# Optimization experiments

Measured on AMD Instinct MI355X. Metric: run time of the kernel, lower is better.

Reference implementation:

```python
"""Hybrid streaming encoder trunk: one inference step for two request groups sharing weights.

Each layer (DEPTH layers, identical structure, separate weights):
  adaLN(c) -> shift/scale/gate for two sub-layers
  mixing sub-layer: RMSNorm, modulate, ONE combined input projection D_MODEL -> D_IN whose columns are
    partitioned into  [pool channels (512) | sgu u (512) | sgu v (512)],
    mixer A: multi-scale causal average pooling (4 channel groups, trailing windows 2/4/8/16,
             cumulative-sum form) minus the token, per-group linear map, per-channel scale
    mixer B: gMLP spatial gating unit on 128-position chunks, 4 head groups, each with its own
             lower-triangular (diagonal included) 128x128 position-mixing matrix and bias
    outputs concatenated [A | B] -> ONE output projection -> gated residual add
  channel sub-layer: RMSNorm, modulate, squared-ReLU MLP (4*D_MODEL) -> gated residual add
Final RMSNorm.

Inputs:
  x_prompt   (BATCH, SEQ, D_MODEL)          first frames of new streams, positions 0..SEQ-1
  x_sample   (DEC_BATCH, DEC_SEQ, D_MODEL)  next frames, positions PAST_LEN..PAST_LEN+DEC_SEQ-1
  state_pool (DEPTH, DEC_BATCH, POOL_KEEP, POOL_WIDTH)  last 15 pooling-input rows per layer
  c_prompt   (BATCH, D_MODEL), c_sample (DEC_BATCH, D_MODEL)  conditioning vectors
  weights (leading DEPTH axis where per layer)
Output tuple:
  y_prompt             (BATCH, SEQ, D_MODEL)
  y_sample             (DEC_BATCH, DEC_SEQ, D_MODEL)
  state_pool_prompt    (DEPTH, BATCH, POOL_KEEP, POOL_WIDTH)      pooling rows left by the prompt
  state_pool_sample    (DEPTH, DEC_BATCH, POOL_KEEP, POOL_WIDTH)  updated pooling rows of the sample group
  state_sgu_v_sample   (DEPTH, DEC_BATCH, DEC_SEQ, SGU_WIDTH)     normalised v rows of the open 128-chunk
"""
import jax, jax.numpy as jnp
from jax import lax

D_MODEL = 1024
BATCH = 16
SEQ = 4096
DEPTH = 2
DEC_BATCH = 8
DEC_SEQ = 64
PAST_LEN = 4096

D_MIX = D_MODEL
POOL_WIDTH = D_MIX // 2
POOL_GROUPS = 4
POOL_GROUP_DIM = POOL_WIDTH // POOL_GROUPS
POOL_WINDOWS = (2, 4, 8, 16)
POOL_KEEP = max(POOL_WINDOWS) - 1
SGU_WIDTH = D_MIX - POOL_WIDTH
SGU_HEADS = 4
SGU_HEAD_DIM = SGU_WIDTH // SGU_HEADS
SGU_CHUNK = 128
D_IN = POOL_WIDTH + 2 * SGU_WIDTH
D_FF = 4 * D_MODEL
N_MOD = 6
EPS = 1e-6


def rms_norm(x, g):
    xf = x.astype(jnp.float32)
    y = xf * lax.rsqrt(jnp.mean(xf * xf, axis=-1, keepdims=True) + EPS)
    return (y * g.astype(jnp.float32)).astype(x.dtype)


def layer_norm(x, g, b):
    xf = x.astype(jnp.float32)
    mu = jnp.mean(xf, axis=-1, keepdims=True)
    var = jnp.mean(jnp.square(xf - mu), axis=-1, keepdims=True)
    y = (xf - mu) * lax.rsqrt(var + EPS)
    return (y * g.astype(jnp.float32) + b.astype(jnp.float32)).astype(x.dtype)


def pool_mixer(a, prev, pos0, w_pool, scale):
    """a: (B, L, POOL_WIDTH), prev: (B, POOL_KEEP, POOL_WIDTH) earlier pooling-input rows.
    Trailing mean over window w (count = frames available) minus the token, per-group linear, scale."""
    B, L, _ = a.shape
    xp = jnp.concatenate([prev.astype(a.dtype), a], axis=1)
    xf = xp.astype(jnp.float32)
    csum = jnp.concatenate([jnp.zeros((B, 1, POOL_WIDTH), jnp.float32),
                            jnp.cumsum(xf, axis=1)], axis=1)
    pos = pos0 + jnp.arange(L, dtype=jnp.int32)
    means = []
    for g, w in enumerate(POOL_WINDOWS):
        sl = slice(g * POOL_GROUP_DIM, (g + 1) * POOL_GROUP_DIM)
        hi = csum[:, POOL_KEEP + 1:, sl]
        lo = csum[:, POOL_KEEP + 1 - w:POOL_KEEP + 1 - w + L, sl]
        cnt = jnp.minimum(pos + 1, w).astype(jnp.float32)
        means.append((hi - lo) / cnt[None, :, None])
    pooled = jnp.concatenate(means, axis=-1)
    d = (pooled - a.astype(jnp.float32)).astype(a.dtype)
    d = d.reshape(B, L, POOL_GROUPS, POOL_GROUP_DIM)
    out = jnp.einsum('blgc,gcd->blgd', d, w_pool).reshape(B, L, POOL_WIDTH) * scale
    new_prev = xp[:, -POOL_KEEP:]
    return out, new_prev


def spatial_gating(u, v, w_s, b_s):
    """u, v: (B, L, SGU_WIDTH); chunks of SGU_CHUNK positions (or one open chunk of L < SGU_CHUNK).
    out = u * (tril(W_s) v + b) per head group."""
    B, L, _ = v.shape
    T = min(L, SGU_CHUNK)
    n = L // T
    mask = jnp.tril(jnp.ones((T, T), dtype=bool))
    w = jnp.where(mask[None], w_s[:, :T, :T], jnp.zeros((), w_s.dtype))
    vh = v.reshape(B, n, T, SGU_HEADS, SGU_HEAD_DIM)
    mixed = jnp.einsum('hts,bnshc->bnthc', w, vh) + b_s[:, :T].T[None, None, :, :, None]
    return u * mixed.reshape(B, L, SGU_WIDTH)


def trunk_layer(x, c, prev_pool, pos0, w_ada, b_ada, norm_mix_g, w_in, w_pool, pool_scale,
                v_norm_g, v_norm_b, w_spatial, b_spatial, w_out, norm_ffn_g, w_ff1, w_ff2):
    mod = jax.nn.silu(c) @ w_ada + b_ada
    sh1, sc1, g1, sh2, sc2, g2 = jnp.split(mod, N_MOD, axis=-1)
    h = rms_norm(x, norm_mix_g) * (1.0 + sc1[:, None]) + sh1[:, None]
    z = h @ w_in
    a = z[..., :POOL_WIDTH]
    u = jax.nn.gelu(z[..., POOL_WIDTH:POOL_WIDTH + SGU_WIDTH], approximate=False)
    v = layer_norm(jax.nn.gelu(z[..., POOL_WIDTH + SGU_WIDTH:], approximate=False), v_norm_g, v_norm_b)
    ya, new_prev = pool_mixer(a, prev_pool, pos0, w_pool, pool_scale)
    yb = spatial_gating(u, v, w_spatial, b_spatial)
    x = x + g1[:, None] * (jnp.concatenate([ya, yb], axis=-1) @ w_out)
    h2 = rms_norm(x, norm_ffn_g) * (1.0 + sc2[:, None]) + sh2[:, None]
    f = jnp.square(jax.nn.relu(h2 @ w_ff1)) @ w_ff2
    x = x + g2[:, None] * f
    return x, new_prev, v


def setup_inputs(seed: int = 0) -> dict:
    key = jax.random.key(seed)
    ks = jax.random.split(key, 20)
    f32 = jnp.float32
    nrm = lambda k, shape: jax.random.normal(k, shape, f32)
    return {
        "x_prompt": nrm(ks[0], (BATCH, SEQ, D_MODEL)),
        "x_sample": nrm(ks[1], (DEC_BATCH, DEC_SEQ, D_MODEL)),
        "state_pool": nrm(ks[2], (DEPTH, DEC_BATCH, POOL_KEEP, POOL_WIDTH)),
        "c_prompt": nrm(ks[3], (BATCH, D_MODEL)),
        "c_sample": nrm(ks[4], (DEC_BATCH, D_MODEL)),
        "w_ada": nrm(ks[5], (DEPTH, D_MODEL, N_MOD * D_MODEL)) * (0.5 * D_MODEL ** -0.5),
        "b_ada": nrm(ks[6], (DEPTH, N_MOD * D_MODEL)) * 0.02,
        "norm_mix_g": 1.0 + 0.05 * nrm(ks[7], (DEPTH, D_MODEL)),
        "w_in": nrm(ks[8], (DEPTH, D_MODEL, D_IN)) * D_MODEL ** -0.5,
        "w_pool": nrm(ks[9], (DEPTH, POOL_GROUPS, POOL_GROUP_DIM, POOL_GROUP_DIM)) * POOL_GROUP_DIM ** -0.5,
        "pool_scale": 1.0 + 0.1 * nrm(ks[10], (DEPTH, POOL_WIDTH)),
        "v_norm_g": 1.0 + 0.05 * nrm(ks[11], (DEPTH, SGU_WIDTH)),
        "v_norm_b": 0.02 * nrm(ks[12], (DEPTH, SGU_WIDTH)),
        "w_spatial": nrm(ks[13], (DEPTH, SGU_HEADS, SGU_CHUNK, SGU_CHUNK)) * SGU_CHUNK ** -0.5,
        "b_spatial": 1.0 + 0.1 * nrm(ks[14], (DEPTH, SGU_HEADS, SGU_CHUNK)),
        "w_out": nrm(ks[15], (DEPTH, D_MIX, D_MODEL)) * D_MIX ** -0.5,
        "norm_ffn_g": 1.0 + 0.05 * nrm(ks[16], (DEPTH, D_MODEL)),
        "w_ff1": nrm(ks[17], (DEPTH, D_MODEL, D_FF)) * D_MODEL ** -0.5,
        "w_ff2": nrm(ks[18], (DEPTH, D_FF, D_MODEL)) * D_FF ** -0.5,
        "final_norm_g": 1.0 + 0.05 * nrm(ks[19], (D_MODEL,)),
    }


def reference(x_prompt, x_sample, state_pool, c_prompt, c_sample, w_ada, b_ada, norm_mix_g, w_in,
              w_pool, pool_scale, v_norm_g, v_norm_b, w_spatial, b_spatial, w_out, norm_ffn_g,
              w_ff1, w_ff2, final_norm_g):
    xp, xs = x_prompt, x_sample
    pool_p, pool_s, v_s = [], [], []
    for l in range(DEPTH):
        lw = (w_ada[l], b_ada[l], norm_mix_g[l], w_in[l], w_pool[l], pool_scale[l], v_norm_g[l],
              v_norm_b[l], w_spatial[l], b_spatial[l], w_out[l], norm_ffn_g[l], w_ff1[l], w_ff2[l])
        prev0 = jnp.zeros((xp.shape[0], POOL_KEEP, POOL_WIDTH), xp.dtype)
        xp, np_p, _ = trunk_layer(xp, c_prompt, prev0, 0, *lw)
        xs, np_s, vs = trunk_layer(xs, c_sample, state_pool[l], PAST_LEN, *lw)
        pool_p.append(np_p)
        pool_s.append(np_s)
        v_s.append(vs)
    y_prompt = rms_norm(xp, final_norm_g)
    y_sample = rms_norm(xs, final_norm_g)
    state_pool_prompt = jnp.stack(pool_p, axis=0)
    state_pool_sample = jnp.stack(pool_s, axis=0)
    state_sgu_v_sample = jnp.stack(v_s, axis=0)
    return (y_prompt, y_sample, state_pool_prompt, state_pool_sample, state_sgu_v_sample)
```

## Files before the change

### kernel.hip

```cpp
#include <hip/hip_runtime.h>
#include <hip/hip_cooperative_groups.h>
#include <cstdio>
namespace cg = cooperative_groups;

#ifndef MK_SINGLE
#define MK_SINGLE 1
#endif

#define LAS __attribute__((address_space(3)))
typedef unsigned short bf16_t;
typedef short bf16x8 __attribute__((ext_vector_type(8)));
typedef short s16x4 __attribute__((ext_vector_type(4)));
typedef float f32x4 __attribute__((ext_vector_type(4)));
typedef float f32x2 __attribute__((ext_vector_type(2)));
typedef unsigned u32x4 __attribute__((ext_vector_type(4)));
typedef unsigned u32x2 __attribute__((ext_vector_type(2)));

constexpr int D = 1024, NBP = 16, SEQ = 4096, MP = NBP * SEQ, NBS = 8, DSEQ = 64, MS = NBS * DSEQ, MT = MP + MS;
constexpr int DIN = 1536, DFF = 4096, DEPTH = 2, NBT = NBP + NBS, PW = 512, SW = 512, NMOD = 6 * D;
constexpr float EPS = 1e-6f;
constexpr int NTHREADS = 512;
constexpr int LDX = D + 64, LDF = DFF + 64;

constexpr size_t WS_WIN_T = 0;
constexpr size_t WS_WOUT_T = WS_WIN_T + (size_t)DEPTH * DIN * LDX * 2;
constexpr size_t WS_W1_T = WS_WOUT_T + (size_t)DEPTH * D * LDX * 2;
constexpr size_t WS_W2_T = WS_W1_T + (size_t)DEPTH * DFF * LDX * 2;
constexpr size_t WS_WP_T = WS_W2_T + (size_t)DEPTH * D * LDF * 2;
constexpr size_t WS_WSP = WS_WP_T + (size_t)DEPTH * 4 * 128 * 128 * 2;
constexpr size_t WS_MOD = WS_WSP + (size_t)DEPTH * 4 * 128 * 128 * 2;
constexpr size_t WS_SHWIN = WS_MOD + (size_t)DEPTH * NBT * NMOD * 4;
constexpr size_t WS_SHW1 = WS_SHWIN + (size_t)DEPTH * NBT * DIN * 4;
constexpr size_t WS_SSQ1 = WS_SHW1 + (size_t)DEPTH * NBT * DFF * 4;
constexpr size_t WS_SSQ2 = WS_SSQ1 + (size_t)MT * 16 * 4;
constexpr size_t WS_STV = WS_SSQ2 + (size_t)MT * 16 * 4;
constexpr size_t WS_XG = WS_STV + (size_t)MT * 16 * 4;
constexpr size_t WS_F1 = WS_XG + (size_t)MT * LDX * 2;
constexpr size_t WS_A = WS_F1;
constexpr size_t WS_U = WS_A + (size_t)MT * PW * 2;
constexpr size_t WS_GV = WS_U + (size_t)MT * SW * 2;
constexpr size_t WS_CAT = WS_GV + (size_t)MT * SW * 2;
constexpr size_t WS_END = WS_F1 + (size_t)MT * LDF * 2;

constexpr size_t OUT_Y = 0;
constexpr size_t OUT_SPP = (size_t)MT * D;
constexpr size_t OUT_SPS = OUT_SPP + (size_t)DEPTH * NBP * 15 * PW;
constexpr size_t OUT_SV = OUT_SPS + (size_t)DEPTH * NBS * 15 * PW;

struct Params {
    const float* in[20];
    float* out;
    unsigned char* ws;
    int ph_lo, ph_hi;
};
enum { I_XP = 0, I_XS, I_SPOOL, I_CP, I_CS, I_WADA, I_BADA, I_GMIX, I_WIN, I_WPOOL, I_PSCALE, I_VG, I_VB, I_WSP, I_BSP, I_WOUT, I_GFFN, I_W1, I_W2, I_GFIN };

__device__ __forceinline__ unsigned cvt_pk_bf16(float lo, float hi) { unsigned r; asm volatile("v_cvt_pk_bf16_f32 %0, %1, %2" : "=v"(r) : "v"(lo), "v"(hi)); return r; }
__device__ __forceinline__ float bflo(unsigned w) { return __uint_as_float(w << 16); }
__device__ __forceinline__ float bfhi(unsigned w) { return __uint_as_float(w & 0xffff0000u); }
__device__ __forceinline__ int batch_of(int row) { return row < MP ? (row >> 12) : NBP + ((row - MP) >> 6); }
__device__ __forceinline__ f32x2 gelu_pk(f32x2 v) {
    const f32x2 av = __builtin_elementwise_abs(v), d = av * 0.2316418882f + 1.0f;
    f32x2 t; t.x = __builtin_amdgcn_rcpf(d.x); t.y = __builtin_amdgcn_rcpf(d.y);
    f32x2 q = t * 0.5307027145f + (-0.7265760135f); q = q * t + 0.7107068705f; q = q * t + (-0.142248368f); q = q * t + 0.127414796f; q = q * t;
    const f32x2 s = (v * v) * (-0.72134752044f);
    f32x2 e; e.x = __builtin_amdgcn_exp2f(s.x); e.y = __builtin_amdgcn_exp2f(s.y);
    const f32x2 m = v * (q * e), r = v - m;
    f32x2 o; o.x = v.x < 0.f ? m.x : r.x; o.y = v.y < 0.f ? m.y : r.y; return o;
}
__device__ __forceinline__ f32x4 gelu4(f32x4 v) { f32x2 a = gelu_pk((f32x2){v[0], v[1]}), b = gelu_pk((f32x2){v[2], v[3]}); return (f32x4){a.x, a.y, b.x, b.y}; }
__device__ __forceinline__ float wave_sum(float v) {
#pragma unroll
    for (int o = 32; o >= 1; o >>= 1) v += __shfl_xor(v, o);
    return v;
}
__device__ __forceinline__ float quad_row_sum(float v) { v += __shfl_xor(v, 16); v += __shfl_xor(v, 32); return v; }

namespace pg8 {
constexpr int BM = 256, BK = 64, HALF = 128, HTB = HALF * BK * 2, STAGE_BYTES = 8 * HTB, NXCD = 8, WGM = 8;
__device__ __forceinline__ int lds_byte(int r, int c) { const int st = (r >> 4) * 2 + (c >> 5), rr = r & 15, cc = c & 31, ob = rr * 64 + cc * 2; return st * 1024 + (ob ^ (((ob >> 9) & 1) << 5)); }
__device__ __forceinline__ void stage_rc(int b, int& R, int& C) { const int st = b / 1024, sb = b % 1024, swz = sb ^ (((sb >> 9) & 1) << 5); R = (st >> 1) * 16 + swz / 64; C = (st & 1) * 32 + (swz % 64) / 2; }
struct Unit { int pm, pn; };
struct Gemm { const bf16_t* A; const bf16_t* Bt; int M, N, K, lda, ldb; };
struct StaticOrder {
    int nM, nN, nwg, G, c;
    __device__ void init(int M, int N, int G_, int c_) { nM = M / BM; nN = N / BM; nwg = nM * nN; G = G_; c = c_; }
    __device__ bool next(int i, Unit& u) const {
        const long L = (long)i * G + c; if (L >= nwg) return false;
        int wgid = (int)L; { const int q = nwg / NXCD, r = nwg % NXCD, xcd = wgid % NXCD, off = wgid / NXCD; wgid = (xcd < r ? xcd * (q + 1) : r * (q + 1) + (xcd - r) * q) + off; }
        const int nig = WGM * nN, gid = wgid / nig, fm = gid * WGM, gsz = (nM - fm) < WGM ? (nM - fm) : WGM;
        u.pm = fm + ((wgid % nig) % gsz); u.pn = (wgid % nig) / gsz; return true;
    }
};

template <class Epi>
__device__ __forceinline__ void gemm_phase(LAS unsigned char* lds, const Gemm g, const StaticOrder& S, const Epi& E) {
    int tid_ = threadIdx.x; asm volatile("" : "+v"(tid_));
    const int tid = tid_, wid = __builtin_amdgcn_readfirstlane(tid >> 6), lane = tid & 63, wr = wid >> 2, wc = wid & 3, fr = lane & 15, fq = lane >> 4;
    const int K = g.K, nt = K / BK;
    unsigned voffA[2], voffB[2];
#pragma unroll
    for (int i = 0; i < 2; ++i) { int R, C; stage_rc(tid * 16 + i * 8192, R, C); voffA[i] = (unsigned)(R * g.lda + C) * 2u; voffB[i] = (unsigned)(R * g.ldb + C) * 2u; }
    const size_t kstep = (size_t)(BK * 2);
    const size_t hstepA = (size_t)HALF * g.lda * 2, hstepB = (size_t)HALF * g.ldb * 2;
    const size_t tstepA = 2 * hstepA, tstepB = 2 * hstepB;
    const unsigned ldsw = (unsigned)wid * 1024u;
    const int aoff = lds_byte(wr * 64 + fr, fq * 8), boff = lds_byte(wc * 32 + fr, fq * 8);
#define PG8_SA(b, h) (((b) * 2 + (h)) * HTB)
#define PG8_SB(b, h) ((4 + (b) * 2 + (h)) * HTB)
#define PG8_STAGE(bufoff, gbase, voff) do { _Pragma("unroll") for (int _i = 0; _i < 2; ++_i) \
        __builtin_amdgcn_global_load_lds((const unsigned*)((const char*)(gbase) + (voff)[_i]), (LAS unsigned*)(lds + (bufoff) + ldsw + _i * 8192), 16, 0, 0); } while (0)
#define PG8_LDA(dst, b, h) do { _Pragma("unroll") for (int m = 0; m < 4; ++m) _Pragma("unroll") for (int k = 0; k < 2; ++k) dst[m][k] = *(const LAS bf16x8*)(lds + PG8_SA(b, h) + aoff + m * 2048 + k * 1024); } while (0)
#define PG8_LDB(dst, b, h) do { _Pragma("unroll") for (int n = 0; n < 2; ++n) _Pragma("unroll") for (int k = 0; k < 2; ++k) dst[n][k] = *(const LAS bf16x8*)(lds + PG8_SB(b, h) + boff + n * 2048 + k * 1024); } while (0)
#define PG8_MMA(ai, bj, At, Bt) do { __builtin_amdgcn_s_setprio(1); _Pragma("unroll") for (int m = 0; m < 4; ++m) _Pragma("unroll") for (int n = 0; n < 2; ++n) _Pragma("unroll") for (int k = 0; k < 2; ++k) \
        acc[ai][bj][m][n] = __builtin_amdgcn_mfma_f32_16x16x32_bf16(Bt[n][k], At[m][k], acc[ai][bj][m][n], 0, 0, 0); __builtin_amdgcn_s_setprio(0); } while (0)
#define PG8_WAIT_V(n) asm volatile("s_waitcnt vmcnt(" #n ")" ::: "memory")
#define PG8_WAIT_L(n) asm volatile("s_waitcnt lgkmcnt(" #n ")" ::: "memory")
#define PG8_BAR __builtin_amdgcn_s_barrier()
#define PG8_SCHED __builtin_amdgcn_sched_barrier(0)
    Unit cur, nxt; int ui = 0;
    if (!S.next(0, cur)) return;
    f32x4 acc[2][2][4][2];
#pragma unroll
    for (int a = 0; a < 2; ++a)
#pragma unroll
        for (int b = 0; b < 2; ++b)
#pragma unroll
            for (int m = 0; m < 4; ++m)
#pragma unroll
                for (int n = 0; n < 2; ++n) acc[a][b][m][n] = (f32x4){0.f, 0.f, 0.f, 0.f};
    bf16x8 At[4][2], B0[2][2], B1[2][2];
    const char* cA = (const char*)g.A + (size_t)cur.pm * tstepA; const char* cB = (const char*)g.Bt + (size_t)cur.pn * tstepB;
    PG8_STAGE(PG8_SB(0, 0), cB, voffB); PG8_STAGE(PG8_SA(0, 0), cA, voffA); PG8_STAGE(PG8_SB(0, 1), cB + hstepB, voffB); PG8_STAGE(PG8_SA(0, 1), cA + hstepA, voffA);
    if (wr == 1) PG8_BAR;
    PG8_WAIT_V(4); PG8_BAR;
    PG8_STAGE(PG8_SB(1, 0), cB + kstep, voffB); PG8_STAGE(PG8_SA(1, 0), cA + kstep, voffA); PG8_STAGE(PG8_SB(1, 1), cB + hstepB + kstep, voffB);
    PG8_WAIT_V(6); PG8_BAR;
    for (;;) {
        const bool has_next = S.next(ui + 1, nxt);
        const char* nA = has_next ? (const char*)g.A + (size_t)nxt.pm * tstepA : cA; const char* nB = has_next ? (const char*)g.Bt + (size_t)nxt.pn * tstepB : cB;
        for (int t = 0; t < nt; t += 2) {
            const bool last = (t == nt - 2);
            const char* a1 = cA + (size_t)(t + 1) * kstep;
            const char* a2 = last ? nA : cA + (size_t)(t + 2) * kstep; const char* b2 = last ? nB : cB + (size_t)(t + 2) * kstep;
            const char* a3 = a2 + kstep; const char* b3 = b2 + kstep;
            PG8_LDB(B0, 0, 0); PG8_SCHED; PG8_LDA(At, 0, 0); PG8_STAGE(PG8_SA(1, 1), a1 + hstepA, voffA);
            PG8_WAIT_L(8); PG8_BAR; PG8_WAIT_L(0); PG8_MMA(0, 0, At, B0); PG8_BAR; PG8_SCHED;
            PG8_LDB(B1, 0, 1); PG8_STAGE(PG8_SB(0, 0), b2, voffB);
            PG8_BAR; PG8_WAIT_L(0); PG8_MMA(0, 1, At, B1); PG8_BAR;
            PG8_LDA(At, 0, 1); PG8_STAGE(PG8_SA(0, 0), a2, voffA);
            PG8_BAR; PG8_WAIT_L(0); PG8_MMA(1, 0, At, B0); PG8_BAR; PG8_SCHED;
            PG8_STAGE(PG8_SB(0, 1), b2 + hstepB, voffB);
            PG8_WAIT_V(6); PG8_BAR; PG8_MMA(1, 1, At, B1); PG8_BAR;
            PG8_LDB(B0, 1, 0); PG8_SCHED; PG8_LDA(At, 1, 0); PG8_STAGE(PG8_SA(0, 1), a2 + hstepA, voffA);
            PG8_WAIT_L(8); PG8_BAR; PG8_WAIT_L(0); PG8_MMA(0, 0, At, B0); PG8_BAR; PG8_SCHED;
            PG8_LDB(B1, 1, 1); PG8_STAGE(PG8_SB(1, 0), b3, voffB);
            PG8_BAR; PG8_WAIT_L(0); PG8_MMA(0, 1, At, B1); PG8_BAR;
            PG8_LDA(At, 1, 1); PG8_STAGE(PG8_SA(1, 0), a3, voffA);
            PG8_BAR; PG8_WAIT_L(0); PG8_MMA(1, 0, At, B0); PG8_BAR; PG8_SCHED;
            PG8_STAGE(PG8_SB(1, 1), b3 + hstepB, voffB);
            PG8_WAIT_V(6); PG8_BAR; PG8_MMA(1, 1, At, B1); PG8_BAR;
        }
        E(acc, cur, wr, wc, fr, fq);
        if (!has_next) break;
#pragma unroll
        for (int a = 0; a < 2; ++a)
#pragma unroll
            for (int b = 0; b < 2; ++b)
#pragma unroll
                for (int m = 0; m < 4; ++m)
#pragma unroll
                    for (int n = 0; n < 2; ++n) acc[a][b][m][n] = (f32x4){0.f, 0.f, 0.f, 0.f};
        cur = nxt; cA = nA; cB = nB; ++ui;
    }
    PG8_WAIT_V(0);
    if (wr == 0) PG8_BAR;
    PG8_BAR;
#undef PG8_SA
#undef PG8_SB
#undef PG8_STAGE
#undef PG8_LDA
#undef PG8_LDB
#undef PG8_MMA
#undef PG8_WAIT_V
#undef PG8_WAIT_L
#undef PG8_BAR
#undef PG8_SCHED
}
}

typedef f32x4 AccT[2][2][4][2];

__device__ __forceinline__ f32x4 ldg4(const void* base, unsigned off) { return *(const f32x4*)((const char*)base + off); }
__device__ __forceinline__ void stg4(void* base, unsigned off, f32x4 v) { *(f32x4*)((char*)base + off) = v; }
__device__ __forceinline__ void stg2(void* base, unsigned off, u32x2 v) { *(u32x2*)((char*)base + off) = v; }
__device__ __forceinline__ void stf2(void* base, unsigned off, f32x2 v) { *(f32x2*)((char*)base + off) = v; }
__device__ __forceinline__ void stf1(void* base, unsigned off, float v) { *(float*)((char*)base + off) = v; }
__device__ __forceinline__ u32x2 pack4(f32x4 z) { u32x2 w; w.x = cvt_pk_bf16(z[0], z[1]); w.y = cvt_pk_bf16(z[2], z[3]); return w; }
constexpr unsigned CO[2][2] = {{0u, 16u}, {128u, 144u}};

struct EpiIn {
    const float* ssq1; const float* shw; bf16_t* A; bf16_t* U; bf16_t* GV; float* stv;
    __device__ __forceinline__ void operator()(const AccT& acc, const pg8::Unit& u, int wr, int wc, int fr, int fq) const {
        const int rowu = u.pm * 256 + wr * 64;
        const unsigned colb = (unsigned)(u.pn * 256 + wc * 32 + 4 * fq), rowb = (unsigned)(rowu + fr);
        bf16_t* const dbase = u.pn < 2 ? A : (u.pn < 4 ? U - 512 : GV - 1024);
#pragma unroll
        for (int ai = 0; ai < 2; ++ai) {
            const float* bias = shw + (size_t)batch_of(rowu + ai * 128) * DIN;
            f32x4 pp[4], bv[2][2];
#pragma unroll
            for (int m = 0; m < 4; ++m) pp[m] = ldg4(ssq1, ((rowb + ai * 128 + m * 16) * 16 + fq * 4) * 4);
#pragma unroll
            for (int bj = 0; bj < 2; ++bj)
#pragma unroll
                for (int n = 0; n < 2; ++n) bv[bj][n] = ldg4(bias, (colb + CO[bj][n]) * 4);
            float rstd[4], s1[4], s2[4];
#pragma unroll
            for (int m = 0; m < 4; ++m) { const f32x4 p = pp[m]; rstd[m] = rsqrtf(quad_row_sum((p[0] + p[1]) + (p[2] + p[3])) * (1.0f / D) + EPS); }
#pragma unroll
            for (int m = 0; m < 4; ++m) {
                const unsigned row = rowb + ai * 128 + m * 16;
                float t1 = 0.f, t2 = 0.f;
#pragma unroll
                for (int bj = 0; bj < 2; ++bj)
#pragma unroll
                    for (int n = 0; n < 2; ++n) {
                        f32x4 z = acc[ai][bj][m][n] * rstd[m] + bv[bj][n];
                        if (u.pn >= 2) z = gelu4(z);
                        if (u.pn >= 4) { t1 += (z[0] + z[1]) + (z[2] + z[3]); t2 += (z[0] * z[0] + z[1] * z[1]) + (z[2] * z[2] + z[3] * z[3]); }
                        stg2(dbase, (row * 512 + colb + CO[bj][n]) * 2, pack4(z));
                    }
                s1[m] = t1; s2[m] = t2;
            }
            if (u.pn >= 4) {
#pragma unroll
                for (int m = 0; m < 4; ++m) {
                    const float a = quad_row_sum(s1[m]), b = quad_row_sum(s2[m]);
                    if (fq == 0) stf2(stv, ((rowb + ai * 128 + m * 16) * 16 + ((u.pn - 4) * 4 + wc) * 2) * 4, (f32x2){a, b});
                }
            }
        }
    }
};
struct EpiRes {
    const float* xp; const float* xs; const float* xres_in;
    float* xres; const float* gate;
    const float* gnext; const float* scnext;
    bf16_t* XG; float* ssq;
    __device__ __forceinline__ void operator()(const AccT& acc, const pg8::Unit& u, int wr, int wc, int fr, int fq) const {
        const int rowu = u.pm * 256 + wr * 64;
        const unsigned colb = (unsigned)(u.pn * 256 + wc * 32 + 4 * fq), rowb = (unsigned)(rowu + fr);
        const float* const xin = xres_in ? xres_in : (u.pm >= MP / 256 ? xs - (size_t)MP * D : xp);
        float ssr[8];
        f32x4 gt[2][2], gm[2][2];
        f32x4 ring[3][2][2];
        int bcur = -1;
#define ER_LOADROW(r_, slot_) do { const unsigned ro_ = (rowb + ((r_) >> 2) * 128 + ((r_) & 3) * 16) * D + colb; \
            _Pragma("unroll") for (int bj = 0; bj < 2; ++bj) _Pragma("unroll") for (int n = 0; n < 2; ++n) ring[slot_][bj][n] = ldg4(xin, (ro_ + CO[bj][n]) * 4); } while (0)
#pragma unroll
        for (int r = 0; r < 8; ++r) {
            const int ai = r >> 2, m = r & 3; const unsigned row = rowb + ai * 128 + m * 16;
            if (r == 0 || r == 4) {
                const int b = batch_of(rowu + ai * 128);
                if (b != bcur) {
                    bcur = b;
#pragma unroll
                    for (int bj = 0; bj < 2; ++bj)
#pragma unroll
                        for (int n = 0; n < 2; ++n) {
                            const unsigned co = (colb + CO[bj][n]) * 4;
                            gt[bj][n] = ldg4(gate + (size_t)b * NMOD, co);
                            if (gnext) gm[bj][n] = ldg4(gnext, co) * (ldg4(scnext + (size_t)b * NMOD, co) + 1.0f);
                            else gm[bj][n] = (f32x4){0.f, 0.f, 0.f, 0.f};
                        }
                }
            }
            if (r == 0) { ER_LOADROW(0, 0); ER_LOADROW(1, 1); }
            if (r + 2 < 8) ER_LOADROW(r + 2, (r + 2) % 3);
            float ss = 0.f;
#pragma unroll
            for (int bj = 0; bj < 2; ++bj)
#pragma unroll
                for (int n = 0; n < 2; ++n) {
                    const unsigned eo = row * D + colb + CO[bj][n];
                    const f32x4 x1 = ring[r % 3][bj][n] + gt[bj][n] * acc[ai][bj][m][n];
                    stg4(xres, eo * 4, x1);
                    ss += (x1[0] * x1[0] + x1[1] * x1[1]) + (x1[2] * x1[2] + x1[3] * x1[3]);
                    if (gnext) stg2(XG, (row * LDX + colb + CO[bj][n]) * 2, pack4(x1 * gm[bj][n]));
                }
            ssr[r] = ss;
        }
#undef ER_LOADROW
#pragma unroll
        for (int r = 0; r < 8; ++r) { const float t = quad_row_sum(ssr[r]); if (fq == 0) stf1(ssq, ((rowb + (r >> 2) * 128 + (r & 3) * 16) * 16 + u.pn * 4 + wc) * 4, t); }
    }
};
struct EpiFf1 {
    const float* ssq2; const float* shw; bf16_t* F1;
    __device__ __forceinline__ void operator()(const AccT& acc, const pg8::Unit& u, int wr, int wc, int fr, int fq) const {
        const int rowu = u.pm * 256 + wr * 64;
        const unsigned colb = (unsigned)(u.pn * 256 + wc * 32 + 4 * fq), rowb = (unsigned)(rowu + fr);
#pragma unroll
        for (int ai = 0; ai < 2; ++ai) {
            const float* bias = shw + (size_t)batch_of(rowu + ai * 128) * DFF;
            f32x4 pp[4], bv[2][2];
#pragma unroll
            for (int m = 0; m < 4; ++m) pp[m] = ldg4(ssq2, ((rowb + ai * 128 + m * 16) * 16 + fq * 4) * 4);
#pragma unroll
            for (int bj = 0; bj < 2; ++bj)
#pragma unroll
                for (int n = 0; n < 2; ++n) bv[bj][n] = ldg4(bias, (colb + CO[bj][n]) * 4);
            float rstd[4];
#pragma unroll
            for (int m = 0; m < 4; ++m) { const f32x4 p = pp[m]; rstd[m] = rsqrtf(quad_row_sum((p[0] + p[1]) + (p[2] + p[3])) * (1.0f / D) + EPS); }
#pragma unroll
            for (int m = 0; m < 4; ++m) {
                const unsigned row = rowb + ai * 128 + m * 16;
#pragma unroll
                for (int bj = 0; bj < 2; ++bj)
#pragma unroll
                    for (int n = 0; n < 2; ++n) {
                        f32x4 z = acc[ai][bj][m][n] * rstd[m] + bv[bj][n];
                        z = __builtin_elementwise_max(z, (f32x4){0.f, 0.f, 0.f, 0.f}); z = z * z;
                        stg2(F1, (row * LDF + colb + CO[bj][n]) * 2, pack4(z));
                    }
            }
        }
    }
};

typedef const __attribute__((address_space(4))) Params* KArgs;
__device__ __forceinline__ KArgs kargs() { KArgs k = (KArgs)__builtin_amdgcn_kernarg_segment_ptr(); asm volatile("" : "+s"(k)); return k; }
struct Ctx {
    KArgs k;
    LAS unsigned char* lds; int tid, lane, wid, G, bx;
};

__device__ __forceinline__ void gemv24_unit(const Ctx& c, int mode, const float* vsrc, int vstride, const float* W, int ldw, int n0, const float* bias, float* out, int ldo) {
    LAS float* tbl = (LAS float*)c.lds;
    __syncthreads();
    for (int i = c.tid; i < NBT * D; i += NTHREADS) {
        const int b = i >> 10, k = i & 1023; float v;
        if (mode == 0) { const float x = b < NBP ? c.k->in[I_CP][b * D + k] : c.k->in[I_CS][(b - NBP) * D + k]; v = x / (1.0f + __expf(-x)); }
        else v = vsrc[(size_t)b * vstride + k];
        tbl[k * NBT + b] = v;
    }
    __syncthreads();
    const int ks = c.tid >> 6, j = c.tid & 63;
    float acc[NBT];
#pragma unroll
    for (int b = 0; b < NBT; ++b) acc[b] = 0.f;
    const float* wp = W + (size_t)(ks * 128) * ldw + n0 + j;
#pragma unroll 4
    for (int kk = 0; kk < 128; ++kk) {
        const float w = wp[(size_t)kk * ldw];
        const LAS f32x4* t4 = (const LAS f32x4*)(tbl + (ks * 128 + kk) * NBT);
#pragma unroll
        for (int q = 0; q < 6; ++q) { const f32x4 t = t4[q]; acc[4 * q + 0] += t[0] * w; acc[4 * q + 1] += t[1] * w; acc[4 * q + 2] += t[2] * w; acc[4 * q + 3] += t[3] * w; }
    }
    __syncthreads();
    LAS float* red = (LAS float*)c.lds;
#pragma unroll
    for (int b = 0; b < NBT; ++b) red[(ks * NBT + b) * 64 + j] = acc[b];
    __syncthreads();
    for (int o = c.tid; o < NBT * 64; o += NTHREADS) {
        const int b = o >> 6, jj = o & 63; float s = bias ? bias[n0 + jj] : 0.f;
#pragma unroll
        for (int q = 0; q < 8; ++q) s += red[(q * NBT + b) * 64 + jj];
        out[(size_t)b * ldo + n0 + jj] = s;
    }
}
__device__ __forceinline__ void transpose_unit(const Ctx& c, const float* W, int ldt, int N, int k0, int n0, bf16_t* Wt, const float* nscale) {
    LAS float* tile = (LAS float*)c.lds;
    __syncthreads();
    { const int r = c.tid >> 4, c4 = c.tid & 15;
#pragma unroll
      for (int i = 0; i < 2; ++i) { const int kk = r + 32 * i; const f32x4 v = *(const f32x4*)(W + (size_t)(k0 + kk) * N + n0 + c4 * 4);
          tile[kk * 65 + c4 * 4 + 0] = v[0]; tile[kk * 65 + c4 * 4 + 1] = v[1]; tile[kk * 65 + c4 * 4 + 2] = v[2]; tile[kk * 65 + c4 * 4 + 3] = v[3]; } }
    __syncthreads();
    { const int nn = c.tid >> 3, k8 = c.tid & 7; const float s = nscale ? nscale[n0 + nn] : 1.0f; float f[8];
#pragma unroll
      for (int j = 0; j < 8; ++j) f[j] = tile[(k8 * 8 + j) * 65 + nn] * s;
      u32x4 w; w.x = cvt_pk_bf16(f[0], f[1]); w.y = cvt_pk_bf16(f[2], f[3]); w.z = cvt_pk_bf16(f[4], f[5]); w.w = cvt_pk_bf16(f[6], f[7]);
      *(u32x4*)(Wt + (size_t)(n0 + nn) * ldt + k0 + k8 * 8) = w; }
}

constexpr int NU_MOD = DEPTH * (NMOD / 64);
constexpr int T_IN = 16 * 24, T_OUT = 16 * 16, T_F1 = 16 * 64, T_F2 = 64 * 16, T_LAYER = T_IN + T_OUT + T_F1 + T_F2;
constexpr int NU_TR = DEPTH * T_LAYER, NU_WP = DEPTH * 4 * 4, NU_WS = DEPTH * 4 * 4;
constexpr int NU_I0 = NU_MOD + NU_TR + NU_WP + NU_WS;
__device__ void phase_init0(const Ctx& c) {
    float* mod = (float*)(c.k->ws + WS_MOD);
    for (int u = c.bx; u < NU_I0; u += c.G) {
        if (u < NU_MOD) {
            const int l = u / (NMOD / 64), nb = u % (NMOD / 64);
            gemv24_unit(c, 0, nullptr, 0, c.k->in[I_WADA] + (size_t)l * D * NMOD, NMOD, nb * 64, c.k->in[I_BADA] + (size_t)l * NMOD, mod + (size_t)l * NBT * NMOD, NMOD);
        } else if (u < NU_MOD + NU_TR) {
            const int v = u - NU_MOD, l = v / T_LAYER; int r = v % T_LAYER;
            if (r < T_IN) transpose_unit(c, c.k->in[I_WIN] + (size_t)l * D * DIN, LDX, DIN, (r / 24) * 64, (r % 24) * 64, (bf16_t*)(c.k->ws + WS_WIN_T) + (size_t)l * DIN * LDX, nullptr);
            else if ((r -= T_IN) < T_OUT) transpose_unit(c, c.k->in[I_WOUT] + (size_t)l * D * D, LDX, D, (r / 16) * 64, (r % 16) * 64, (bf16_t*)(c.k->ws + WS_WOUT_T) + (size_t)l * D * LDX, nullptr);
            else if ((r -= T_OUT) < T_F1) transpose_unit(c, c.k->in[I_W1] + (size_t)l * D * DFF, LDX, DFF, (r / 64) * 64, (r % 64) * 64, (bf16_t*)(c.k->ws + WS_W1_T) + (size_t)l * DFF * LDX, nullptr);
            else { r -= T_F1; transpose_unit(c, c.k->in[I_W2] + (size_t)l * DFF * D, LDF, D, (r / 16) * 64, (r % 16) * 64, (bf16_t*)(c.k->ws + WS_W2_T) + (size_t)l * D * LDF, nullptr); }
        } else if (u < NU_MOD + NU_TR + NU_WP) {
            const int v = u - NU_MOD - NU_TR, lg = v >> 2, t = v & 3, l = lg >> 2, g = lg & 3;
            transpose_unit(c, c.k->in[I_WPOOL] + (size_t)lg * 128 * 128, 128, 128, (t >> 1) * 64, (t & 1) * 64, (bf16_t*)(c.k->ws + WS_WP_T) + (size_t)lg * 128 * 128, c.k->in[I_PSCALE] + l * PW + g * 128);
        } else {
            const int v = u - NU_MOD - NU_TR - NU_WP, lh = v >> 2, t = v & 3, t0 = (t >> 1) * 64, s0 = (t & 1) * 64;
            const int tt = t0 + (c.tid >> 3), s8 = s0 + (c.tid & 7) * 8;
            const float* src = c.k->in[I_WSP] + ((size_t)lh * 128 + tt) * 128 + s8;
            const f32x4 a = *(const f32x4*)src, b = *(const f32x4*)(src + 4);
            float f[8] = {a[0], a[1], a[2], a[3], b[0], b[1], b[2], b[3]};
#pragma unroll
            for (int j = 0; j < 8; ++j) if (s8 + j > tt) f[j] = 0.f;
            u32x4 w; w.x = cvt_pk_bf16(f[0], f[1]); w.y = cvt_pk_bf16(f[2], f[3]); w.z = cvt_pk_bf16(f[4], f[5]); w.w = cvt_pk_bf16(f[6], f[7]);
            *(u32x4*)((bf16_t*)(c.k->ws + WS_WSP) + ((size_t)lh * 128 + tt) * 128 + s8) = w;
        }
    }
}
constexpr int NU_SH_L = DIN / 64 + DFF / 64;
__device__ void phase_init1(const Ctx& c) {
    const float* mod = (const float*)(c.k->ws + WS_MOD);
    for (int u = c.bx; u < DEPTH * NU_SH_L; u += c.G) {
        const int l = u / NU_SH_L, r = u % NU_SH_L;
        const float* ml = mod + (size_t)l * NBT * NMOD;
        if (r < DIN / 64) gemv24_unit(c, 1, ml + 0 * D, NMOD, c.k->in[I_WIN] + (size_t)l * D * DIN, DIN, r * 64, nullptr, (float*)(c.k->ws + WS_SHWIN) + (size_t)l * NBT * DIN, DIN);
        else gemv24_unit(c, 1, ml + 3 * D, NMOD, c.k->in[I_W1] + (size_t)l * D * DFF, DFF, (r - DIN / 64) * 64, nullptr, (float*)(c.k->ws + WS_SHW1) + (size_t)l * NBT * DFF, DFF);
    }
    bf16_t* XG = (bf16_t*)(c.k->ws + WS_XG); float* ssq1 = (float*)(c.k->ws + WS_SSQ1);
    const float* gm = c.k->in[I_GMIX];
    for (int rg = c.bx; rg < MT / 8; rg += c.G) {
        const int row = rg * 8 + c.wid, b = batch_of(row);
        const float* xr = row < MP ? c.k->in[I_XP] + (size_t)row * D : c.k->in[I_XS] + (size_t)(row - MP) * D;
        const float* sc = mod + (size_t)b * NMOD + 1 * D;
        float ss = 0.f;
#pragma unroll
        for (int i = 0; i < 4; ++i) {
            const int k = i * 256 + c.lane * 4;
            const f32x4 x = *(const f32x4*)(xr + k), g = *(const f32x4*)(gm + k), s = *(const f32x4*)(sc + k);
            ss += (x[0] * x[0] + x[1] * x[1]) + (x[2] * x[2] + x[3] * x[3]);
            const f32x4 xg = x * (g * (s + 1.0f));
            u32x2 w; w.x = cvt_pk_bf16(xg[0], xg[1]); w.y = cvt_pk_bf16(xg[2], xg[3]);
            *(u32x2*)(XG + (size_t)row * LDX + k) = w;
        }
        ss = wave_sum(ss);
        if (c.lane < 16) ssq1[(size_t)row * 16 + c.lane] = c.lane == 0 ? ss : 0.f;
    }
}
constexpr int TP = 272;
__device__ __forceinline__ void unpack8(u32x4 v, float* f) { f[0] = bflo(v.x); f[1] = bfhi(v.x); f[2] = bflo(v.y); f[3] = bfhi(v.y); f[4] = bflo(v.z); f[5] = bfhi(v.z); f[6] = bflo(v.w); f[7] = bfhi(v.w); }
__device__ __forceinline__ u32x4 pack8(const float* f) { u32x4 w; w.x = cvt_pk_bf16(f[0], f[1]); w.y = cvt_pk_bf16(f[2], f[3]); w.z = cvt_pk_bf16(f[4], f[5]); w.w = cvt_pk_bf16(f[6], f[7]); return w; }
__device__ void phase_mixer(const Ctx& c, int l) {
    LAS unsigned char* tA = c.lds; LAS unsigned char* tB = c.lds + 128 * TP; LAS unsigned char* tX = c.lds + 256 * TP;
    unsigned char* ws = c.k->ws; float* outp = c.k->out;
    const bf16_t* Ab = (const bf16_t*)(ws + WS_A); const bf16_t* Ub = (const bf16_t*)(ws + WS_U); const bf16_t* GVb = (const bf16_t*)(ws + WS_GV);
    bf16_t* CAT = (bf16_t*)(ws + WS_CAT); const float* stv = (const float*)(ws + WS_STV);
    const bf16_t* WpT = (const bf16_t*)(ws + WS_WP_T) + (size_t)l * 4 * 128 * 128;
    const bf16_t* Wsp = (const bf16_t*)(ws + WS_WSP) + (size_t)l * 4 * 128 * 128;
    const int lane = c.lane, wid = c.wid, i15 = lane & 15, kq = lane >> 4, c8 = c.tid & 15, r0 = c.tid >> 4;
    constexpr int NCH = MP / 128 + NBS;
    for (int u = c.bx; u < NCH * 8; u += c.G) {
        const int ct = u >> 3, j = u & 7;
        const bool samp = ct >= MP / 128;
        const int sb = ct - MP / 128;
        const int row0 = samp ? MP + sb * DSEQ : ct * 128, nrows = samp ? DSEQ : 128, bm = samp ? NBP + sb : (ct >> 5), tseq0 = samp ? SEQ : (ct & 31) * 128;
        const int ntb = nrows >> 4;
        bf16_t* const cbase = CAT + (size_t)row0 * LDX + (j < 4 ? j * 128 : 512 + (j - 4) * 128) + 16 * wid + 4 * kq;
        __syncthreads();
        if (j < 4) {
            const int g = j, w = 2 << g;
            {
                u32x4 wv[4], xv[5];
#pragma unroll
                for (int i = 0; i < 4; ++i) wv[i] = *(const u32x4*)(WpT + ((size_t)g * 128 + r0 + 32 * i) * 128 + c8 * 8);
                const bf16_t* ap = Ab + (size_t)row0 * PW + g * 128 + c8 * 8;
#pragma unroll
                for (int i = 0; i < 5; ++i) {
                    const int rr = r0 + 32 * i, t = rr - 15;
                    xv[i] = (u32x4){0u, 0u, 0u, 0u};
                    if (rr < 143 && t < nrows) {
                        if (t >= 0 || (!samp && tseq0 > 0)) xv[i] = *(const u32x4*)(ap + (ptrdiff_t)t * PW);
                        else if (samp) { const float* sp = c.k->in[I_SPOOL] + (((size_t)l * NBS + sb) * 15 + rr) * PW + g * 128 + c8 * 8;
                            const f32x4 p0 = *(const f32x4*)sp, p1 = *(const f32x4*)(sp + 4);
                            xv[i].x = cvt_pk_bf16(p0[0], p0[1]); xv[i].y = cvt_pk_bf16(p0[2], p0[3]); xv[i].z = cvt_pk_bf16(p1[0], p1[1]); xv[i].w = cvt_pk_bf16(p1[2], p1[3]); }
                    }
                }
#pragma unroll
                for (int i = 0; i < 4; ++i) *(LAS u32x4*)(tB + (r0 + 32 * i) * TP + c8 * 16) = wv[i];
#pragma unroll
                for (int i = 0; i < 5; ++i) { const int rr = r0 + 32 * i; if (rr < 143) *(LAS u32x4*)(tX + rr * TP + c8 * 16) = xv[i]; }
            }
            __syncthreads();
#pragma unroll 1
            for (int i = 0; i < 4; ++i) {
                const int t = r0 + 32 * i;
                if (t < nrows) {
                    const LAS unsigned char* xp0 = tX + (t + 15) * TP + c8 * 16;
                    float a0[8], s[8], tmp[8];
                    unpack8(*(const LAS u32x4*)xp0, a0);
#pragma unroll
                    for (int k = 0; k < 8; ++k) s[k] = a0[k];
#pragma unroll 2
                    for (int jj = 1; jj < w; ++jj) { unpack8(*(const LAS u32x4*)(xp0 - jj * TP), tmp);
#pragma unroll
                        for (int k = 0; k < 8; ++k) s[k] += tmp[k]; }
                    const int pos1 = tseq0 + t + 1; const float inv = 1.0f / (float)(pos1 < w ? pos1 : w);
                    float dd[8];
#pragma unroll
                    for (int k = 0; k < 8; ++k) dd[k] = s[k] * inv - a0[k];
                    *(LAS u32x4*)(tA + t * TP + c8 * 16) = pack8(dd);
                    float* so = nullptr;
                    if (!samp && (ct & 31) == 31 && t >= 113) so = outp + OUT_SPP + (((size_t)l * NBP + bm) * 15 + (t - 113)) * PW + g * 128 + c8 * 8;
                    if (samp && t >= 49) so = outp + OUT_SPS + (((size_t)l * NBS + sb) * 15 + (t - 49)) * PW + g * 128 + c8 * 8;
                    if (so) { *(f32x4*)so = (f32x4){a0[0], a0[1], a0[2], a0[3]}; *(f32x4*)(so + 4) = (f32x4){a0[4], a0[5], a0[6], a0[7]}; }
                }
            }
            __syncthreads();
            f32x4 acc[8];
#pragma unroll
            for (int tb = 0; tb < 8; ++tb) acc[tb] = (f32x4){0.f, 0.f, 0.f, 0.f};
#pragma unroll
            for (int kk = 0; kk < 4; ++kk) {
                const bf16x8 bf = *(const LAS bf16x8*)(tB + (16 * wid + i15) * TP + kk * 64 + kq * 16);
#pragma unroll
                for (int tb = 0; tb < 8; ++tb) if (tb < ntb) {
                    const bf16x8 af = *(const LAS bf16x8*)(tA + (16 * tb + i15) * TP + kk * 64 + kq * 16);
                    acc[tb] = __builtin_amdgcn_mfma_f32_16x16x32_bf16(bf, af, acc[tb], 0, 0, 0); }
            }
#pragma unroll
            for (int tb = 0; tb < 8; ++tb) if (tb < ntb) *(u32x2*)(cbase + (size_t)(16 * tb + i15) * LDX) = pack4(acc[tb]);
        } else {
            const int h = j - 4;
            u32x2 uu[8]; float bsv[8];
            {
                u32x4 wv[4], gvv[4]; float sv[4];
#pragma unroll
                for (int i = 0; i < 4; ++i) wv[i] = *(const u32x4*)(Wsp + ((size_t)h * 128 + r0 + 32 * i) * 128 + c8 * 8);
#pragma unroll
                for (int i = 0; i < 4; ++i) {
                    const int sr = r0 + 32 * i; gvv[i] = (u32x4){0u, 0u, 0u, 0u}; sv[i] = 0.f;
                    if (sr < nrows) { const int row = row0 + sr; gvv[i] = *(const u32x4*)(GVb + (size_t)row * SW + h * 128 + c8 * 8); sv[i] = stv[(size_t)row * 16 + c8]; }
                }
                const float* vg = c.k->in[I_VG] + l * SW + h * 128 + c8 * 8; const float* vb = c.k->in[I_VB] + l * SW + h * 128 + c8 * 8;
                const f32x4 g0 = *(const f32x4*)vg, g1 = *(const f32x4*)(vg + 4), b0 = *(const f32x4*)vb, b1 = *(const f32x4*)(vb + 4);
#pragma unroll
                for (int tb = 0; tb < 8; ++tb) { uu[tb] = (u32x2){0u, 0u}; bsv[tb] = 0.f;
                    if (tb < ntb) { uu[tb] = *(const u32x2*)(Ub + (size_t)(row0 + 16 * tb + i15) * SW + h * 128 + 16 * wid + 4 * kq);
                                    bsv[tb] = c.k->in[I_BSP][((size_t)l * 4 + h) * 128 + 16 * tb + i15]; } }
#pragma unroll
                for (int i = 0; i < 4; ++i) *(LAS u32x4*)(tA + (r0 + 32 * i) * TP + c8 * 16) = wv[i];
#pragma unroll
                for (int i = 0; i < 4; ++i) {
                    const int sr = r0 + 32 * i;
                    float sx = sv[i]; sx += __shfl_xor(sx, 2); sx += __shfl_xor(sx, 4); sx += __shfl_xor(sx, 8);
                    const float so_ = __shfl_xor(sx, 1);
                    const float sum = (c8 & 1) ? so_ : sx, sq = (c8 & 1) ? sx : so_;
                    u32x4 outv = (u32x4){0u, 0u, 0u, 0u};
                    if (sr < nrows) {
                        float gvf[8]; unpack8(gvv[i], gvf);
                        const float mean = sum * (1.0f / SW); float var = sq * (1.0f / SW) - mean * mean; var = var < 0.f ? 0.f : var;
                        const float rstd = rsqrtf(var + EPS);
                        float vl[8];
#pragma unroll
                        for (int k = 0; k < 4; ++k) { vl[k] = (gvf[k] - mean) * rstd * g0[k] + b0[k]; vl[4 + k] = (gvf[4 + k] - mean) * rstd * g1[k] + b1[k]; }
                        if (samp) { float* so = outp + OUT_SV + (((size_t)l * NBS + sb) * DSEQ + sr) * SW + h * 128 + c8 * 8;
                            *(f32x4*)so = (f32x4){vl[0], vl[1], vl[2], vl[3]}; *(f32x4*)(so + 4) = (f32x4){vl[4], vl[5], vl[6], vl[7]}; }
                        outv = pack8(vl);
                    }
                    *(LAS u32x4*)(tB + sr * TP + c8 * 16) = outv;
                }
            }
            __syncthreads();
            f32x4 acc[8];
#pragma unroll
            for (int tb = 0; tb < 8; ++tb) acc[tb] = (f32x4){0.f, 0.f, 0.f, 0.f};
            const int q = i15 >> 2, p = lane & 3;
#pragma unroll
            for (int kk = 0; kk < 4; ++kk) {
                LAS unsigned char* vp = tB + (32 * kk + 8 * kq + q) * TP + (16 * wid + 4 * p) * 2;
                const s16x4 lo = __builtin_amdgcn_ds_read_tr16_b64_v4i16((LAS s16x4*)vp);
                const s16x4 hi = __builtin_amdgcn_ds_read_tr16_b64_v4i16((LAS s16x4*)(vp + 4 * TP));
                const bf16x8 vf = __builtin_shufflevector(lo, hi, 0, 1, 2, 3, 4, 5, 6, 7);
#pragma unroll
                for (int tb = 0; tb < 8; ++tb) if (tb >= 2 * kk && tb < ntb) {
                    const bf16x8 af = *(const LAS bf16x8*)(tA + (16 * tb + i15) * TP + kk * 64 + kq * 16);
                    acc[tb] = __builtin_amdgcn_mfma_f32_16x16x32_bf16(vf, af, acc[tb], 0, 0, 0); }
            }
#pragma unroll
            for (int tb = 0; tb < 8; ++tb) if (tb < ntb) {
                f32x4 o = acc[tb]; const u32x2 w2 = uu[tb]; const float bs = bsv[tb];
                o = (f32x4){bflo(w2.x) * (o[0] + bs), bfhi(w2.x) * (o[1] + bs), bflo(w2.y) * (o[2] + bs), bfhi(w2.y) * (o[3] + bs)};
                *(u32x2*)(cbase + (size_t)(16 * tb + i15) * LDX) = pack4(o);
            }
        }
    }
}
__device__ void phase_final(const Ctx& c) {
    const float* ssq1 = (const float*)(c.k->ws + WS_SSQ1); const float* gf = c.k->in[I_GFIN];
    for (int rg = c.bx; rg < MT / 8; rg += c.G) {
        const int row = rg * 8 + c.wid;
        float p = c.lane < 16 ? ssq1[(size_t)row * 16 + c.lane] : 0.f;
        p = wave_sum(p);
        const float rstd = rsqrtf(p * (1.0f / D) + EPS);
        float* xr = c.k->out + OUT_Y + (size_t)row * D;
#pragma unroll
        for (int i = 0; i < 4; ++i) { const int k = i * 256 + c.lane * 4; const f32x4 x = *(const f32x4*)(xr + k), g = *(const f32x4*)(gf + k); *(f32x4*)(xr + k) = x * rstd * g; }
    }
}

constexpr int NPHASE = 2 + 5 * DEPTH + 1;
__global__ void __launch_bounds__(NTHREADS, 2) mk_fwd(Params p) {
    __shared__ __attribute__((aligned(16))) unsigned char shm[pg8::STAGE_BYTES];
    cg::grid_group grid = cg::this_grid();
    Ctx c;
    c.k = kargs(); c.lds = (LAS unsigned char*)shm;
    c.tid = threadIdx.x; c.lane = c.tid & 63; c.wid = __builtin_amdgcn_readfirstlane(c.tid >> 6); c.G = gridDim.x; c.bx = blockIdx.x;
#ifndef PHMASK
#define PHMASK 0xffff
#endif
#define PHON(k) ((PHMASK >> (k)) & 1)
#ifndef DUPMASK
#define DUPMASK 0
#endif
#define DUPN(k) (((DUPMASK >> (k)) & 1) ? 2 : 1)
    for (int ph = p.ph_lo; ph < p.ph_hi; ++ph) {
        { int t_ = threadIdx.x; asm volatile("" : "+v"(t_)); c.tid = t_; c.lane = t_ & 63; c.wid = __builtin_amdgcn_readfirstlane(t_ >> 6); c.k = kargs(); }
        unsigned char* ws = c.k->ws;
        const float* mod = (const float*)(ws + WS_MOD);
        if (ph == 0) { for (int r_ = 0; r_ < DUPN(0); ++r_) phase_init0(c); }
        else if (ph == 1) { for (int r_ = 0; r_ < DUPN(1); ++r_) phase_init1(c); }
        else if (ph == NPHASE - 1) { if (PHON(7)) phase_final(c); }
        else {
            const int l = (ph - 2) / 5, s = (ph - 2) % 5;
            const float* modl = mod + (size_t)l * NBT * NMOD;
            pg8::StaticOrder S;
            if (s == 0 && PHON(2)) {
                pg8::Gemm g{(const bf16_t*)(ws + WS_XG), (const bf16_t*)(ws + WS_WIN_T) + (size_t)l * DIN * LDX, MT, DIN, D, LDX, LDX}; S.init(MT, DIN, c.G, c.bx);
                EpiIn E{(const float*)(ws + WS_SSQ1), (const float*)(ws + WS_SHWIN) + (size_t)l * NBT * DIN, (bf16_t*)(ws + WS_A), (bf16_t*)(ws + WS_U), (bf16_t*)(ws + WS_GV), (float*)(ws + WS_STV)};
                for (int r_ = 0; r_ < DUPN(2); ++r_) pg8::gemm_phase<EpiIn>(c.lds, g, S, E);
            } else if (s == 1 && PHON(3)) {
                for (int r_ = 0; r_ < DUPN(3); ++r_) phase_mixer(c, l);
            } else if (s == 2 && PHON(4)) {
                pg8::Gemm g{(const bf16_t*)(ws + WS_CAT), (const bf16_t*)(ws + WS_WOUT_T) + (size_t)l * D * LDX, MT, D, D, LDX, LDX}; S.init(MT, D, c.G, c.bx);
                EpiRes E{c.k->in[I_XP], c.k->in[I_XS], l == 0 ? nullptr : c.k->out + OUT_Y, c.k->out + OUT_Y, modl + 2 * D, c.k->in[I_GFFN] + l * D, modl + 4 * D, (bf16_t*)(ws + WS_XG), (float*)(ws + WS_SSQ2)};
                pg8::gemm_phase<EpiRes>(c.lds, g, S, E);
            } else if (s == 3 && PHON(5)) {
                pg8::Gemm g{(const bf16_t*)(ws + WS_XG), (const bf16_t*)(ws + WS_W1_T) + (size_t)l * DFF * LDX, MT, DFF, D, LDX, LDX}; S.init(MT, DFF, c.G, c.bx);
                EpiFf1 E{(const float*)(ws + WS_SSQ2), (const float*)(ws + WS_SHW1) + (size_t)l * NBT * DFF, (bf16_t*)(ws + WS_F1)};
                for (int r_ = 0; r_ < DUPN(5); ++r_) pg8::gemm_phase<EpiFf1>(c.lds, g, S, E);
            } else if (s == 4 && PHON(6)) {
                pg8::Gemm g{(const bf16_t*)(ws + WS_F1), (const bf16_t*)(ws + WS_W2_T) + (size_t)l * D * LDF, MT, D, DFF, LDF, LDF}; S.init(MT, D, c.G, c.bx);
                const bool more = (l + 1 < DEPTH);
                EpiRes E{c.k->in[I_XP], c.k->in[I_XS], c.k->out + OUT_Y, c.k->out + OUT_Y, modl + 5 * D, more ? c.k->in[I_GMIX] + (l + 1) * D : nullptr, mod + (size_t)(more ? l + 1 : l) * NBT * NMOD + 1 * D,
                         (bf16_t*)(ws + WS_XG), (float*)(ws + WS_SSQ1)};
                pg8::gemm_phase<EpiRes>(c.lds, g, S, E);
            }
        }
        if (ph + 1 < p.ph_hi) grid.sync();
    }
}

extern "C" void kernel_launch(void* const* d_in, const int* in_sizes, int n_in, void* d_out, int out_size, void* d_ws, size_t ws_size, hipStream_t stream) {
    static int grid_blocks = 0;
    if (!grid_blocks) {
        int dev = 0, cus = 0, per_cu = 0;
        hipGetDevice(&dev);
        hipDeviceGetAttribute(&cus, hipDeviceAttributeMultiprocessorCount, dev);
        hipOccupancyMaxActiveBlocksPerMultiprocessor(&per_cu, mk_fwd, NTHREADS, 0);
        if (per_cu < 1) per_cu = 1;
        if (per_cu > 1) per_cu = 1;
        grid_blocks = cus * per_cu;
        if (n_in != 20 || ws_size < WS_END) fprintf(stderr, "kernel_launch: unexpected n_in %d / ws_size %zu (need %zu)\n", n_in, ws_size, (size_t)WS_END);
    }
    Params p{};
    for (int i = 0; i < 20; ++i) p.in[i] = (const float*)d_in[i];
    p.out = (float*)d_out; p.ws = (unsigned char*)d_ws;
#if MK_SINGLE
    p.ph_lo = 0; p.ph_hi = NPHASE;
    { void* args[] = {&p};
      hipError_t e = hipLaunchCooperativeKernel((void*)mk_fwd, dim3(grid_blocks), dim3(NTHREADS), args, 0, stream);
      if (e != hipSuccess) fprintf(stderr, "cooperative launch failed: %s (grid %d)\n", hipGetErrorString(e), grid_blocks); }
#else
    for (int ph = 0; ph < NPHASE; ++ph) {
        p.ph_lo = ph; p.ph_hi = ph + 1;
        void* args[] = {&p};
        hipError_t e = hipLaunchCooperativeKernel((void*)mk_fwd, dim3(grid_blocks), dim3(NTHREADS), args, 0, stream);
        if (e != hipSuccess) { fprintf(stderr, "cooperative launch failed: %s (grid %d, phase %d)\n", hipGetErrorString(e), grid_blocks, ph); break; }
    }
#endif
}
```

Measured before the change: 4.663 ms.

## Split sample rows into dedicated small-tile GEMM and drop padded leading dimensions

```diff
diff --git a/kernel.hip b/kernel.hip
--- a/kernel.hip
+++ b/kernel.hip
@@ -20,13 +20,12 @@
 constexpr int DIN = 1536, DFF = 4096, DEPTH = 2, NBT = NBP + NBS, PW = 512, SW = 512, NMOD = 6 * D;
 constexpr float EPS = 1e-6f;
 constexpr int NTHREADS = 512;
-constexpr int LDX = D + 64, LDF = DFF + 64;
 
 constexpr size_t WS_WIN_T = 0;
-constexpr size_t WS_WOUT_T = WS_WIN_T + (size_t)DEPTH * DIN * LDX * 2;
-constexpr size_t WS_W1_T = WS_WOUT_T + (size_t)DEPTH * D * LDX * 2;
-constexpr size_t WS_W2_T = WS_W1_T + (size_t)DEPTH * DFF * LDX * 2;
-constexpr size_t WS_WP_T = WS_W2_T + (size_t)DEPTH * D * LDF * 2;
+constexpr size_t WS_WOUT_T = WS_WIN_T + (size_t)DEPTH * DIN * D * 2;
+constexpr size_t WS_W1_T = WS_WOUT_T + (size_t)DEPTH * D * D * 2;
+constexpr size_t WS_W2_T = WS_W1_T + (size_t)DEPTH * DFF * D * 2;
+constexpr size_t WS_WP_T = WS_W2_T + (size_t)DEPTH * DFF * D * 2;
 constexpr size_t WS_WSP = WS_WP_T + (size_t)DEPTH * 4 * 128 * 128 * 2;
 constexpr size_t WS_MOD = WS_WSP + (size_t)DEPTH * 4 * 128 * 128 * 2;
 constexpr size_t WS_SHWIN = WS_MOD + (size_t)DEPTH * NBT * NMOD * 4;
@@ -35,12 +34,12 @@
 constexpr size_t WS_SSQ2 = WS_SSQ1 + (size_t)MT * 16 * 4;
 constexpr size_t WS_STV = WS_SSQ2 + (size_t)MT * 16 * 4;
 constexpr size_t WS_XG = WS_STV + (size_t)MT * 16 * 4;
-constexpr size_t WS_F1 = WS_XG + (size_t)MT * LDX * 2;
+constexpr size_t WS_F1 = WS_XG + (size_t)MT * D * 2;
 constexpr size_t WS_A = WS_F1;
 constexpr size_t WS_U = WS_A + (size_t)MT * PW * 2;
 constexpr size_t WS_GV = WS_U + (size_t)MT * SW * 2;
 constexpr size_t WS_CAT = WS_GV + (size_t)MT * SW * 2;
-constexpr size_t WS_END = WS_F1 + (size_t)MT * LDF * 2;
+constexpr size_t WS_END = WS_F1 + (size_t)MT * DFF * 2;
 
 constexpr size_t OUT_Y = 0;
 constexpr size_t OUT_SPP = (size_t)MT * D;
@@ -81,7 +80,7 @@
 __device__ __forceinline__ int lds_byte(int r, int c) { const int st = (r >> 4) * 2 + (c >> 5), rr = r & 15, cc = c & 31, ob = rr * 64 + cc * 2; return st * 1024 + (ob ^ (((ob >> 9) & 1) << 5)); }
 __device__ __forceinline__ void stage_rc(int b, int& R, int& C) { const int st = b / 1024, sb = b % 1024, swz = sb ^ (((sb >> 9) & 1) << 5); R = (st >> 1) * 16 + swz / 64; C = (st & 1) * 32 + (swz % 64) / 2; }
 struct Unit { int pm, pn; };
-struct Gemm { const bf16_t* A; const bf16_t* Bt; int M, N, K, lda, ldb; };
+struct Gemm { const bf16_t* A; const bf16_t* Bt; int M, N, K; };
 struct StaticOrder {
     int nM, nN, nwg, G, c;
     __device__ void init(int M, int N, int G_, int c_) { nM = M / BM; nN = N / BM; nwg = nM * nN; G = G_; c = c_; }
@@ -100,10 +99,10 @@
     const int K = g.K, nt = K / BK;
     unsigned voffA[2], voffB[2];
 #pragma unroll
-    for (int i = 0; i < 2; ++i) { int R, C; stage_rc(tid * 16 + i * 8192, R, C); voffA[i] = (unsigned)(R * g.lda + C) * 2u; voffB[i] = (unsigned)(R * g.ldb + C) * 2u; }
+    for (int i = 0; i < 2; ++i) { int R, C; stage_rc(tid * 16 + i * 8192, R, C); voffA[i] = (unsigned)(R * K + C) * 2u; voffB[i] = (unsigned)(R * K + C) * 2u; }
     const size_t kstep = (size_t)(BK * 2);
-    const size_t hstepA = (size_t)HALF * g.lda * 2, hstepB = (size_t)HALF * g.ldb * 2;
-    const size_t tstepA = 2 * hstepA, tstepB = 2 * hstepB;
+    const size_t hstep = (size_t)HALF * K * 2;
+    const size_t tstep = 2 * hstep;
     const unsigned ldsw = (unsigned)wid * 1024u;
     const int aoff = lds_byte(wr * 64 + fr, fq * 8), boff = lds_byte(wc * 32 + fr, fq * 8);
 #define PG8_SA(b, h) (((b) * 2 + (h)) * HTB)
@@ -130,35 +129,35 @@
 #pragma unroll
                 for (int n = 0; n < 2; ++n) acc[a][b][m][n] = (f32x4){0.f, 0.f, 0.f, 0.f};
     bf16x8 At[4][2], B0[2][2], B1[2][2];
-    const char* cA = (const char*)g.A + (size_t)cur.pm * tstepA; const char* cB = (const char*)g.Bt + (size_t)cur.pn * tstepB;
-    PG8_STAGE(PG8_SB(0, 0), cB, voffB); PG8_STAGE(PG8_SA(0, 0), cA, voffA); PG8_STAGE(PG8_SB(0, 1), cB + hstepB, voffB); PG8_STAGE(PG8_SA(0, 1), cA + hstepA, voffA);
+    const char* cA = (const char*)g.A + (size_t)cur.pm * tstep; const char* cB = (const char*)g.Bt + (size_t)cur.pn * tstep;
+    PG8_STAGE(PG8_SB(0, 0), cB, voffB); PG8_STAGE(PG8_SA(0, 0), cA, voffA); PG8_STAGE(PG8_SB(0, 1), cB + hstep, voffB); PG8_STAGE(PG8_SA(0, 1), cA + hstep, voffA);
     if (wr == 1) PG8_BAR;
     PG8_WAIT_V(4); PG8_BAR;
-    PG8_STAGE(PG8_SB(1, 0), cB + kstep, voffB); PG8_STAGE(PG8_SA(1, 0), cA + kstep, voffA); PG8_STAGE(PG8_SB(1, 1), cB + hstepB + kstep, voffB);
+    PG8_STAGE(PG8_SB(1, 0), cB + kstep, voffB); PG8_STAGE(PG8_SA(1, 0), cA + kstep, voffA); PG8_STAGE(PG8_SB(1, 1), cB + hstep + kstep, voffB);
     PG8_WAIT_V(6); PG8_BAR;
     for (;;) {
         const bool has_next = S.next(ui + 1, nxt);
-        const char* nA = has_next ? (const char*)g.A + (size_t)nxt.pm * tstepA : cA; const char* nB = has_next ? (const char*)g.Bt + (size_t)nxt.pn * tstepB : cB;
+        const char* nA = has_next ? (const char*)g.A + (size_t)nxt.pm * tstep : cA; const char* nB = has_next ? (const char*)g.Bt + (size_t)nxt.pn * tstep : cB;
         for (int t = 0; t < nt; t += 2) {
             const bool last = (t == nt - 2);
             const char* a1 = cA + (size_t)(t + 1) * kstep;
             const char* a2 = last ? nA : cA + (size_t)(t + 2) * kstep; const char* b2 = last ? nB : cB + (size_t)(t + 2) * kstep;
             const char* a3 = a2 + kstep; const char* b3 = b2 + kstep;
-            PG8_LDB(B0, 0, 0); PG8_SCHED; PG8_LDA(At, 0, 0); PG8_STAGE(PG8_SA(1, 1), a1 + hstepA, voffA);
+            PG8_LDB(B0, 0, 0); PG8_SCHED; PG8_LDA(At, 0, 0); PG8_STAGE(PG8_SA(1, 1), a1 + hstep, voffA);
             PG8_WAIT_L(8); PG8_BAR; PG8_WAIT_L(0); PG8_MMA(0, 0, At, B0); PG8_BAR; PG8_SCHED;
             PG8_LDB(B1, 0, 1); PG8_STAGE(PG8_SB(0, 0), b2, voffB);
             PG8_BAR; PG8_WAIT_L(0); PG8_MMA(0, 1, At, B1); PG8_BAR;
             PG8_LDA(At, 0, 1); PG8_STAGE(PG8_SA(0, 0), a2, voffA);
             PG8_BAR; PG8_WAIT_L(0); PG8_MMA(1, 0, At, B0); PG8_BAR; PG8_SCHED;
-            PG8_STAGE(PG8_SB(0, 1), b2 + hstepB, voffB);
+            PG8_STAGE(PG8_SB(0, 1), b2 + hstep, voffB);
             PG8_WAIT_V(6); PG8_BAR; PG8_MMA(1, 1, At, B1); PG8_BAR;
-            PG8_LDB(B0, 1, 0); PG8_SCHED; PG8_LDA(At, 1, 0); PG8_STAGE(PG8_SA(0, 1), a2 + hstepA, voffA);
+            PG8_LDB(B0, 1, 0); PG8_SCHED; PG8_LDA(At, 1, 0); PG8_STAGE(PG8_SA(0, 1), a2 + hstep, voffA);
             PG8_WAIT_L(8); PG8_BAR; PG8_WAIT_L(0); PG8_MMA(0, 0, At, B0); PG8_BAR; PG8_SCHED;
             PG8_LDB(B1, 1, 1); PG8_STAGE(PG8_SB(1, 0), b3, voffB);
             PG8_BAR; PG8_WAIT_L(0); PG8_MMA(0, 1, At, B1); PG8_BAR;
             PG8_LDA(At, 1, 1); PG8_STAGE(PG8_SA(1, 0), a3, voffA);
             PG8_BAR; PG8_WAIT_L(0); PG8_MMA(1, 0, At, B0); PG8_BAR; PG8_SCHED;
-            PG8_STAGE(PG8_SB(1, 1), b3 + hstepB, voffB);
+            PG8_STAGE(PG8_SB(1, 1), b3 + hstep, voffB);
             PG8_WAIT_V(6); PG8_BAR; PG8_MMA(1, 1, At, B1); PG8_BAR;
         }
         E(acc, cur, wr, wc, fr, fq);
@@ -287,7 +286,7 @@
                     const f32x4 x1 = ring[r % 3][bj][n] + gt[bj][n] * acc[ai][bj][m][n];
                     stg4(xres, eo * 4, x1);
                     ss += (x1[0] * x1[0] + x1[1] * x1[1]) + (x1[2] * x1[2] + x1[3] * x1[3]);
-                    if (gnext) stg2(XG, (row * LDX + colb + CO[bj][n]) * 2, pack4(x1 * gm[bj][n]));
+                    if (gnext) stg2(XG, eo * 2, pack4(x1 * gm[bj][n]));
                 }
             ssr[r] = ss;
         }
@@ -323,7 +322,7 @@
                     for (int n = 0; n < 2; ++n) {
                         f32x4 z = acc[ai][bj][m][n] * rstd[m] + bv[bj][n];
                         z = __builtin_elementwise_max(z, (f32x4){0.f, 0.f, 0.f, 0.f}); z = z * z;
-                        stg2(F1, (row * LDF + colb + CO[bj][n]) * 2, pack4(z));
+                        stg2(F1, (row * DFF + colb + CO[bj][n]) * 2, pack4(z));
                     }
             }
         }
@@ -371,7 +370,7 @@
         out[(size_t)b * ldo + n0 + jj] = s;
     }
 }
-__device__ __forceinline__ void transpose_unit(const Ctx& c, const float* W, int ldt, int N, int k0, int n0, bf16_t* Wt, const float* nscale) {
+__device__ __forceinline__ void transpose_unit(const Ctx& c, const float* W, int K, int N, int k0, int n0, bf16_t* Wt, const float* nscale) {
     LAS float* tile = (LAS float*)c.lds;
     __syncthreads();
     { const int r = c.tid >> 4, c4 = c.tid & 15;
@@ -383,7 +382,7 @@
 #pragma unroll
       for (int j = 0; j < 8; ++j) f[j] = tile[(k8 * 8 + j) * 65 + nn] * s;
       u32x4 w; w.x = cvt_pk_bf16(f[0], f[1]); w.y = cvt_pk_bf16(f[2], f[3]); w.z = cvt_pk_bf16(f[4], f[5]); w.w = cvt_pk_bf16(f[6], f[7]);
-      *(u32x4*)(Wt + (size_t)(n0 + nn) * ldt + k0 + k8 * 8) = w; }
+      *(u32x4*)(Wt + (size_t)(n0 + nn) * K + k0 + k8 * 8) = w; }
 }
 
 constexpr int NU_MOD = DEPTH * (NMOD / 64);
@@ -398,10 +397,10 @@
             gemv24_unit(c, 0, nullptr, 0, c.k->in[I_WADA] + (size_t)l * D * NMOD, NMOD, nb * 64, c.k->in[I_BADA] + (size_t)l * NMOD, mod + (size_t)l * NBT * NMOD, NMOD);
         } else if (u < NU_MOD + NU_TR) {
             const int v = u - NU_MOD, l = v / T_LAYER; int r = v % T_LAYER;
-            if (r < T_IN) transpose_unit(c, c.k->in[I_WIN] + (size_t)l * D * DIN, LDX, DIN, (r / 24) * 64, (r % 24) * 64, (bf16_t*)(c.k->ws + WS_WIN_T) + (size_t)l * DIN * LDX, nullptr);
-            else if ((r -= T_IN) < T_OUT) transpose_unit(c, c.k->in[I_WOUT] + (size_t)l * D * D, LDX, D, (r / 16) * 64, (r % 16) * 64, (bf16_t*)(c.k->ws + WS_WOUT_T) + (size_t)l * D * LDX, nullptr);
-            else if ((r -= T_OUT) < T_F1) transpose_unit(c, c.k->in[I_W1] + (size_t)l * D * DFF, LDX, DFF, (r / 64) * 64, (r % 64) * 64, (bf16_t*)(c.k->ws + WS_W1_T) + (size_t)l * DFF * LDX, nullptr);
-            else { r -= T_F1; transpose_unit(c, c.k->in[I_W2] + (size_t)l * DFF * D, LDF, D, (r / 16) * 64, (r % 16) * 64, (bf16_t*)(c.k->ws + WS_W2_T) + (size_t)l * D * LDF, nullptr); }
+            if (r < T_IN) transpose_unit(c, c.k->in[I_WIN] + (size_t)l * D * DIN, D, DIN, (r / 24) * 64, (r % 24) * 64, (bf16_t*)(c.k->ws + WS_WIN_T) + (size_t)l * DIN * D, nullptr);
+            else if ((r -= T_IN) < T_OUT) transpose_unit(c, c.k->in[I_WOUT] + (size_t)l * D * D, D, D, (r / 16) * 64, (r % 16) * 64, (bf16_t*)(c.k->ws + WS_WOUT_T) + (size_t)l * D * D, nullptr);
+            else if ((r -= T_OUT) < T_F1) transpose_unit(c, c.k->in[I_W1] + (size_t)l * D * DFF, D, DFF, (r / 64) * 64, (r % 64) * 64, (bf16_t*)(c.k->ws + WS_W1_T) + (size_t)l * DFF * D, nullptr);
+            else { r -= T_F1; transpose_unit(c, c.k->in[I_W2] + (size_t)l * DFF * D, DFF, D, (r / 16) * 64, (r % 16) * 64, (bf16_t*)(c.k->ws + WS_W2_T) + (size_t)l * D * DFF, nullptr); }
         } else if (u < NU_MOD + NU_TR + NU_WP) {
             const int v = u - NU_MOD - NU_TR, lg = v >> 2, t = v & 3, l = lg >> 2, g = lg & 3;
             transpose_unit(c, c.k->in[I_WPOOL] + (size_t)lg * 128 * 128, 128, 128, (t >> 1) * 64, (t & 1) * 64, (bf16_t*)(c.k->ws + WS_WP_T) + (size_t)lg * 128 * 128, c.k->in[I_PSCALE] + l * PW + g * 128);
@@ -429,22 +428,26 @@
     }
     bf16_t* XG = (bf16_t*)(c.k->ws + WS_XG); float* ssq1 = (float*)(c.k->ws + WS_SSQ1);
     const float* gm = c.k->in[I_GMIX];
-    for (int rg = c.bx; rg < MT / 8; rg += c.G) {
-        const int row = rg * 8 + c.wid, b = batch_of(row);
-        const float* xr = row < MP ? c.k->in[I_XP] + (size_t)row * D : c.k->in[I_XS] + (size_t)(row - MP) * D;
+    for (int rg = c.bx; rg < MT / 32; rg += c.G) {
+        const int rowb = rg * 32 + c.wid * 4, b = batch_of(rowb);
         const float* sc = mod + (size_t)b * NMOD + 1 * D;
-        float ss = 0.f;
-#pragma unroll
-        for (int i = 0; i < 4; ++i) {
-            const int k = i * 256 + c.lane * 4;
-            const f32x4 x = *(const f32x4*)(xr + k), g = *(const f32x4*)(gm + k), s = *(const f32x4*)(sc + k);
-            ss += (x[0] * x[0] + x[1] * x[1]) + (x[2] * x[2] + x[3] * x[3]);
-            const f32x4 xg = x * (g * (s + 1.0f));
-            u32x2 w; w.x = cvt_pk_bf16(xg[0], xg[1]); w.y = cvt_pk_bf16(xg[2], xg[3]);
-            *(u32x2*)(XG + (size_t)row * LDX + k) = w;
-        }
-        ss = wave_sum(ss);
-        if (c.lane < 16) ssq1[(size_t)row * 16 + c.lane] = c.lane == 0 ? ss : 0.f;
+        f32x4 x[4][4], gmul[4];
+#pragma unroll
+        for (int r = 0; r < 4; ++r) { const int row = rowb + r;
+            const float* xr = row < MP ? c.k->in[I_XP] + (size_t)row * D : c.k->in[I_XS] + (size_t)(row - MP) * D;
+#pragma unroll
+            for (int i = 0; i < 4; ++i) x[r][i] = *(const f32x4*)(xr + i * 256 + c.lane * 4); }
+#pragma unroll
+        for (int i = 0; i < 4; ++i) { const int k = i * 256 + c.lane * 4; gmul[i] = *(const f32x4*)(gm + k) * (*(const f32x4*)(sc + k) + 1.0f); }
+#pragma unroll
+        for (int r = 0; r < 4; ++r) {
+            float ss = 0.f;
+#pragma unroll
+            for (int i = 0; i < 4; ++i) { const f32x4 v = x[r][i]; ss += (v[0] * v[0] + v[1] * v[1]) + (v[2] * v[2] + v[3] * v[3]);
+                *(u32x2*)(XG + (size_t)(rowb + r) * D + i * 256 + c.lane * 4) = pack4(v * gmul[i]); }
+            ss = wave_sum(ss);
+            if (c.lane < 16) ssq1[(size_t)(rowb + r) * 16 + c.lane] = c.lane == 0 ? ss : 0.f;
+        }
     }
 }
 constexpr int TP = 272;
@@ -465,7 +468,7 @@
         const int sb = ct - MP / 128;
         const int row0 = samp ? MP + sb * DSEQ : ct * 128, nrows = samp ? DSEQ : 128, bm = samp ? NBP + sb : (ct >> 5), tseq0 = samp ? SEQ : (ct & 31) * 128;
         const int ntb = nrows >> 4;
-        bf16_t* const cbase = CAT + (size_t)row0 * LDX + (j < 4 ? j * 128 : 512 + (j - 4) * 128) + 16 * wid + 4 * kq;
+        bf16_t* const cbase = CAT + (size_t)row0 * D + (j < 4 ? j * 128 : 512 + (j - 4) * 128) + 16 * wid + 4 * kq;
         __syncthreads();
         if (j < 4) {
             const int g = j, w = 2 << g;
@@ -528,7 +531,7 @@
                     acc[tb] = __builtin_amdgcn_mfma_f32_16x16x32_bf16(bf, af, acc[tb], 0, 0, 0); }
             }
 #pragma unroll
-            for (int tb = 0; tb < 8; ++tb) if (tb < ntb) *(u32x2*)(cbase + (size_t)(16 * tb + i15) * LDX) = pack4(acc[tb]);
+            for (int tb = 0; tb < 8; ++tb) if (tb < ntb) *(u32x2*)(cbase + (size_t)(16 * tb + i15) * D) = pack4(acc[tb]);
         } else {
             const int h = j - 4;
             u32x2 uu[8]; float bsv[8];
@@ -590,21 +593,163 @@
             for (int tb = 0; tb < 8; ++tb) if (tb < ntb) {
                 f32x4 o = acc[tb]; const u32x2 w2 = uu[tb]; const float bs = bsv[tb];
                 o = (f32x4){bflo(w2.x) * (o[0] + bs), bfhi(w2.x) * (o[1] + bs), bflo(w2.y) * (o[2] + bs), bfhi(w2.y) * (o[3] + bs)};
-                *(u32x2*)(cbase + (size_t)(16 * tb + i15) * LDX) = pack4(o);
-            }
-        }
-    }
-}
+                *(u32x2*)(cbase + (size_t)(16 * tb + i15) * D) = pack4(o);
+            }
+        }
+    }
+}
+template <class Epi>
+__device__ __forceinline__ void sample_gemm(const Ctx& c, const bf16_t* A, int lda, const bf16_t* Bt, int ldb, int N, int K, const Epi& E) {
+    LAS unsigned char* tA = c.lds; LAS unsigned char* tB = c.lds + 128 * TP; LAS float* red = (LAS float*)(c.lds + 256 * TP);
+    const int lane = c.lane, wid = c.wid, i15 = lane & 15, kq = lane >> 4, c8 = c.tid & 15, r0 = c.tid >> 4;
+    const int ntn = N >> 7, ntiles = NBS * ntn, nks = K >> 7;
+    for (int tile = c.bx; tile < ntiles; tile += c.G) {
+        const int sb = tile / ntn, n0 = (tile - sb * ntn) * 128;
+        const bf16_t* ap = A + (size_t)(MP + sb * DSEQ + r0) * lda + c8 * 8;
+        const bf16_t* bp = Bt + (size_t)(n0 + r0) * ldb + c8 * 8;
+        u32x4 ra[2], rb[4];
+#pragma unroll
+        for (int i = 0; i < 2; ++i) ra[i] = *(const u32x4*)(ap + (size_t)(32 * i) * lda);
+#pragma unroll
+        for (int i = 0; i < 4; ++i) rb[i] = *(const u32x4*)(bp + (size_t)(32 * i) * ldb);
+        f32x4 acc[4];
+#pragma unroll
+        for (int tb = 0; tb < 4; ++tb) acc[tb] = (f32x4){0.f, 0.f, 0.f, 0.f};
+#pragma unroll 1
+        for (int ks = 0; ks < nks; ++ks) {
+            __syncthreads();
+#pragma unroll
+            for (int i = 0; i < 2; ++i) *(LAS u32x4*)(tA + (r0 + 32 * i) * TP + c8 * 16) = ra[i];
+#pragma unroll
+            for (int i = 0; i < 4; ++i) *(LAS u32x4*)(tB + (r0 + 32 * i) * TP + c8 * 16) = rb[i];
+            __syncthreads();
+            if (ks + 1 < nks) {
+#pragma unroll
+                for (int i = 0; i < 2; ++i) ra[i] = *(const u32x4*)(ap + (size_t)(32 * i) * lda + (ks + 1) * 128);
+#pragma unroll
+                for (int i = 0; i < 4; ++i) rb[i] = *(const u32x4*)(bp + (size_t)(32 * i) * ldb + (ks + 1) * 128);
+            }
+#pragma unroll
+            for (int kk = 0; kk < 4; ++kk) {
+                const bf16x8 bf = *(const LAS bf16x8*)(tB + (16 * wid + i15) * TP + kk * 64 + kq * 16);
+#pragma unroll
+                for (int tb = 0; tb < 4; ++tb) {
+                    const bf16x8 af = *(const LAS bf16x8*)(tA + (16 * tb + i15) * TP + kk * 64 + kq * 16);
+                    acc[tb] = __builtin_amdgcn_mfma_f32_16x16x32_bf16(bf, af, acc[tb], 0, 0, 0); }
+            }
+        }
+        E(c, acc, sb, n0, red);
+    }
+    __syncthreads();
+}
+struct EpiInS {
+    const float* ssq1; const float* shw; bf16_t* A; bf16_t* U; bf16_t* GV; float* stv;
+    __device__ __forceinline__ void operator()(const Ctx& c, const f32x4 (&acc)[4], int sb, int n0, LAS float* red) const {
+        const int i15 = c.lane & 15, kq = c.lane >> 4;
+        const unsigned rowb = (unsigned)(MP + sb * DSEQ + i15), col = (unsigned)(n0 + 16 * c.wid + 4 * kq);
+        f32x4 pp[4];
+#pragma unroll
+        for (int tb = 0; tb < 4; ++tb) pp[tb] = ldg4(ssq1, ((rowb + 16 * tb) * 16 + kq * 4) * 4);
+        const f32x4 bv = ldg4(shw + (size_t)(NBP + sb) * DIN, col * 4);
+        bf16_t* const dbase = n0 < 512 ? A : (n0 < 1024 ? U - 512 : GV - 1024);
+        float s1[4], s2[4];
+#pragma unroll
+        for (int tb = 0; tb < 4; ++tb) {
+            const f32x4 p = pp[tb]; const float rstd = rsqrtf(quad_row_sum((p[0] + p[1]) + (p[2] + p[3])) * (1.0f / D) + EPS);
+            f32x4 z = acc[tb] * rstd + bv;
+            if (n0 >= 512) z = gelu4(z);
+            s1[tb] = (z[0] + z[1]) + (z[2] + z[3]); s2[tb] = (z[0] * z[0] + z[1] * z[1]) + (z[2] * z[2] + z[3] * z[3]);
+            stg2(dbase, ((rowb + 16 * tb) * 512 + col) * 2, pack4(z));
+        }
+        if (n0 >= 1024) {
+#pragma unroll
+            for (int tb = 0; tb < 4; ++tb) { const float a = quad_row_sum(s1[tb]), b = quad_row_sum(s2[tb]);
+                if (kq == 0) { red[(c.wid * 64 + 16 * tb + i15) * 2] = a; red[(c.wid * 64 + 16 * tb + i15) * 2 + 1] = b; } }
+            __syncthreads();
+            if (c.tid < 64) {
+                float a = 0.f, b = 0.f;
+#pragma unroll
+                for (int w = 0; w < 8; ++w) { a += red[(w * 64 + c.tid) * 2]; b += red[(w * 64 + c.tid) * 2 + 1]; }
+                float* dst = stv + (size_t)(MP + sb * DSEQ + c.tid) * 16;
+                *(f32x2*)(dst + ((n0 - 1024) >> 7) * 2) = (f32x2){a, b};
+                if (n0 == 1024) { *(f32x4*)(dst + 8) = (f32x4){0.f, 0.f, 0.f, 0.f}; *(f32x4*)(dst + 12) = (f32x4){0.f, 0.f, 0.f, 0.f}; }
+            }
+        }
+    }
+};
+struct EpiResS {
+    const float* xs; const float* xres_in; float* xres; const float* gate; const float* gnext; const float* scnext; bf16_t* XG; float* ssq;
+    __device__ __forceinline__ void operator()(const Ctx& c, const f32x4 (&acc)[4], int sb, int n0, LAS float* red) const {
+        const int i15 = c.lane & 15, kq = c.lane >> 4, b = NBP + sb;
+        const unsigned rowb = (unsigned)(MP + sb * DSEQ + i15), col = (unsigned)(n0 + 16 * c.wid + 4 * kq);
+        const float* const xin = xres_in ? xres_in : xs - (size_t)MP * D;
+        f32x4 xv[4];
+#pragma unroll
+        for (int tb = 0; tb < 4; ++tb) xv[tb] = ldg4(xin, ((rowb + 16 * tb) * D + col) * 4);
+        const f32x4 gt = ldg4(gate + (size_t)b * NMOD, col * 4);
+        f32x4 gm = (f32x4){0.f, 0.f, 0.f, 0.f};
+        if (gnext) gm = ldg4(gnext, col * 4) * (ldg4(scnext + (size_t)b * NMOD, col * 4) + 1.0f);
+        float ss[4];
+#pragma unroll
+        for (int tb = 0; tb < 4; ++tb) {
+            const unsigned eo = (rowb + 16 * tb) * D + col;
+            const f32x4 x1 = xv[tb] + gt * acc[tb];
+            stg4(xres, eo * 4, x1);
+            ss[tb] = (x1[0] * x1[0] + x1[1] * x1[1]) + (x1[2] * x1[2] + x1[3] * x1[3]);
+            if (gnext) stg2(XG, eo * 2, pack4(x1 * gm));
+        }
+#pragma unroll
+        for (int tb = 0; tb < 4; ++tb) { const float a = quad_row_sum(ss[tb]); if (kq == 0) red[c.wid * 64 + 16 * tb + i15] = a; }
+        __syncthreads();
+        if (c.tid < 64) {
+            float a = 0.f;
+#pragma unroll
+            for (int w = 0; w < 8; ++w) a += red[w * 64 + c.tid];
+            float* dst = ssq + (size_t)(MP + sb * DSEQ + c.tid) * 16;
+            dst[n0 >> 7] = a;
+            if (n0 == 0) { *(f32x4*)(dst + 8) = (f32x4){0.f, 0.f, 0.f, 0.f}; *(f32x4*)(dst + 12) = (f32x4){0.f, 0.f, 0.f, 0.f}; }
+        }
+    }
+};
+struct EpiFf1S {
+    const float* ssq2; const float* shw; bf16_t* F1;
+    __device__ __forceinline__ void operator()(const Ctx& c, const f32x4 (&acc)[4], int sb, int n0, LAS float* red) const {
+        const int i15 = c.lane & 15, kq = c.lane >> 4;
+        const unsigned rowb = (unsigned)(MP + sb * DSEQ + i15), col = (unsigned)(n0 + 16 * c.wid + 4 * kq);
+        f32x4 pp[4];
+#pragma unroll
+        for (int tb = 0; tb < 4; ++tb) pp[tb] = ldg4(ssq2, ((rowb + 16 * tb) * 16 + kq * 4) * 4);
+        const f32x4 bv = ldg4(shw + (size_t)(NBP + sb) * DFF, col * 4);
+#pragma unroll
+        for (int tb = 0; tb < 4; ++tb) {
+            const f32x4 p = pp[tb]; const float rstd = rsqrtf(quad_row_sum((p[0] + p[1]) + (p[2] + p[3])) * (1.0f / D) + EPS);
+            f32x4 z = acc[tb] * rstd + bv;
+            z = __builtin_elementwise_max(z, (f32x4){0.f, 0.f, 0.f, 0.f}); z = z * z;
+            stg2(F1, ((rowb + 16 * tb) * DFF + col) * 2, pack4(z));
+        }
+    }
+};
 __device__ void phase_final(const Ctx& c) {
     const float* ssq1 = (const float*)(c.k->ws + WS_SSQ1); const float* gf = c.k->in[I_GFIN];
-    for (int rg = c.bx; rg < MT / 8; rg += c.G) {
-        const int row = rg * 8 + c.wid;
-        float p = c.lane < 16 ? ssq1[(size_t)row * 16 + c.lane] : 0.f;
-        p = wave_sum(p);
-        const float rstd = rsqrtf(p * (1.0f / D) + EPS);
-        float* xr = c.k->out + OUT_Y + (size_t)row * D;
-#pragma unroll
-        for (int i = 0; i < 4; ++i) { const int k = i * 256 + c.lane * 4; const f32x4 x = *(const f32x4*)(xr + k), g = *(const f32x4*)(gf + k); *(f32x4*)(xr + k) = x * rstd * g; }
+    f32x4 g[4];
+#pragma unroll
+    for (int i = 0; i < 4; ++i) g[i] = *(const f32x4*)(gf + i * 256 + c.lane * 4);
+    for (int rg = c.bx; rg < MT / 32; rg += c.G) {
+        const int rowb = rg * 32 + c.wid * 4;
+        float* xr = c.k->out + OUT_Y + (size_t)rowb * D;
+        f32x4 x[4][4];
+        float p = ssq1[(size_t)rowb * 16 + c.lane];
+#pragma unroll
+        for (int r = 0; r < 4; ++r)
+#pragma unroll
+            for (int i = 0; i < 4; ++i) x[r][i] = *(const f32x4*)(xr + r * D + i * 256 + c.lane * 4);
+        p += __shfl_xor(p, 1); p += __shfl_xor(p, 2); p += __shfl_xor(p, 4); p += __shfl_xor(p, 8);
+#pragma unroll
+        for (int r = 0; r < 4; ++r) {
+            const float rstd = rsqrtf(__shfl(p, 16 * r) * (1.0f / D) + EPS);
+#pragma unroll
+            for (int i = 0; i < 4; ++i) *(f32x4*)(xr + r * D + i * 256 + c.lane * 4) = x[r][i] * rstd * g[i];
+        }
     }
 }
 
@@ -635,22 +780,31 @@
             const float* modl = mod + (size_t)l * NBT * NMOD;
             pg8::StaticOrder S;
             if (s == 0 && PHON(2)) {
-                pg8::Gemm g{(const bf16_t*)(ws + WS_XG), (const bf16_t*)(ws + WS_WIN_T) + (size_t)l * DIN * LDX, MT, DIN, D, LDX, LDX}; S.init(MT, DIN, c.G, c.bx);
+                pg8::Gemm g{(const bf16_t*)(ws + WS_XG), (const bf16_t*)(ws + WS_WIN_T) + (size_t)l * DIN * D, MP, DIN, D}; S.init(MP, DIN, c.G, c.bx);
+                { EpiInS Es{(const float*)(ws + WS_SSQ1), (const float*)(ws + WS_SHWIN) + (size_t)l * NBT * DIN, (bf16_t*)(ws + WS_A), (bf16_t*)(ws + WS_U), (bf16_t*)(ws + WS_GV), (float*)(ws + WS_STV)};
+                  sample_gemm<EpiInS>(c, g.A, D, g.Bt, D, DIN, D, Es); }
                 EpiIn E{(const float*)(ws + WS_SSQ1), (const float*)(ws + WS_SHWIN) + (size_t)l * NBT * DIN, (bf16_t*)(ws + WS_A), (bf16_t*)(ws + WS_U), (bf16_t*)(ws + WS_GV), (float*)(ws + WS_STV)};
                 for (int r_ = 0; r_ < DUPN(2); ++r_) pg8::gemm_phase<EpiIn>(c.lds, g, S, E);
             } else if (s == 1 && PHON(3)) {
                 for (int r_ = 0; r_ < DUPN(3); ++r_) phase_mixer(c, l);
             } else if (s == 2 && PHON(4)) {
-                pg8::Gemm g{(const bf16_t*)(ws + WS_CAT), (const bf16_t*)(ws + WS_WOUT_T) + (size_t)l * D * LDX, MT, D, D, LDX, LDX}; S.init(MT, D, c.G, c.bx);
+                pg8::Gemm g{(const bf16_t*)(ws + WS_CAT), (const bf16_t*)(ws + WS_WOUT_T) + (size_t)l * D * D, MP, D, D}; S.init(MP, D, c.G, c.bx);
+                { EpiResS Es{c.k->in[I_XS], l == 0 ? nullptr : c.k->out + OUT_Y, c.k->out + OUT_Y, modl + 2 * D, c.k->in[I_GFFN] + l * D, modl + 4 * D, (bf16_t*)(ws + WS_XG), (float*)(ws + WS_SSQ2)};
+                  sample_gemm<EpiResS>(c, g.A, D, g.Bt, D, D, D, Es); }
                 EpiRes E{c.k->in[I_XP], c.k->in[I_XS], l == 0 ? nullptr : c.k->out + OUT_Y, c.k->out + OUT_Y, modl + 2 * D, c.k->in[I_GFFN] + l * D, modl + 4 * D, (bf16_t*)(ws + WS_XG), (float*)(ws + WS_SSQ2)};
                 pg8::gemm_phase<EpiRes>(c.lds, g, S, E);
             } else if (s == 3 && PHON(5)) {
-                pg8::Gemm g{(const bf16_t*)(ws + WS_XG), (const bf16_t*)(ws + WS_W1_T) + (size_t)l * DFF * LDX, MT, DFF, D, LDX, LDX}; S.init(MT, DFF, c.G, c.bx);
+                pg8::Gemm g{(const bf16_t*)(ws + WS_XG), (const bf16_t*)(ws + WS_W1_T) + (size_t)l * DFF * D, MP, DFF, D}; S.init(MP, DFF, c.G, c.bx);
+                { EpiFf1S Es{(const float*)(ws + WS_SSQ2), (const float*)(ws + WS_SHW1) + (size_t)l * NBT * DFF, (bf16_t*)(ws + WS_F1)};
+                  sample_gemm<EpiFf1S>(c, g.A, D, g.Bt, D, DFF, D, Es); }
                 EpiFf1 E{(const float*)(ws + WS_SSQ2), (const float*)(ws + WS_SHW1) + (size_t)l * NBT * DFF, (bf16_t*)(ws + WS_F1)};
                 for (int r_ = 0; r_ < DUPN(5); ++r_) pg8::gemm_phase<EpiFf1>(c.lds, g, S, E);
             } else if (s == 4 && PHON(6)) {
-                pg8::Gemm g{(const bf16_t*)(ws + WS_F1), (const bf16_t*)(ws + WS_W2_T) + (size_t)l * D * LDF, MT, D, DFF, LDF, LDF}; S.init(MT, D, c.G, c.bx);
+                pg8::Gemm g{(const bf16_t*)(ws + WS_F1), (const bf16_t*)(ws + WS_W2_T) + (size_t)l * D * DFF, MP, D, DFF}; S.init(MP, D, c.G, c.bx);
                 const bool more = (l + 1 < DEPTH);
+                { EpiResS Es{c.k->in[I_XS], c.k->out + OUT_Y, c.k->out + OUT_Y, modl + 5 * D, more ? c.k->in[I_GMIX] + (l + 1) * D : nullptr, mod + (size_t)(more ? l + 1 : l) * NBT * NMOD + 1 * D,
+                             (bf16_t*)(ws + WS_XG), (float*)(ws + WS_SSQ1)};
+                  sample_gemm<EpiResS>(c, g.A, DFF, g.Bt, DFF, D, DFF, Es); }
                 EpiRes E{c.k->in[I_XP], c.k->in[I_XS], c.k->out + OUT_Y, c.k->out + OUT_Y, modl + 5 * D, more ? c.k->in[I_GMIX] + (l + 1) * D : nullptr, mod + (size_t)(more ? l + 1 : l) * NBT * NMOD + 1 * D,
                          (bf16_t*)(ws + WS_XG), (float*)(ws + WS_SSQ1)};
                 pg8::gemm_phase<EpiRes>(c.lds, g, S, E);
```

Measured after the change: 4.376 ms. 6.2% less time.
